# Kernel tuning notes

Hardware: AMD Instinct MI355X
Metric: run time of the kernel (lower is better)

Reference implementation:

```python
"""Hybrid bidirectional backbone for a diffusion / flow-matching generator over latent tokens.

Each of DEPTH layers (sandwich RMSNorm around every sub-layer, adaLN shift/scale/gate from SiLU(c)):
  1. half-step SwiGLU FFN (macaron, residual weight 1/2)
  2. parallel head-group token mixing: ONE combined input projection whose columns are
     partitioned among three mixers reading the same normalised input:
       - RG-LRU group (Griffin): centred width-4 depthwise conv, block-diagonal gates,
         forward + backward real-gated linear recurrences (separate gate/decay params), GeLU gate
       - GLA group: chunked gated linear attention with low-rank data-dependent key-dim decay,
         forward + backward (separate decay params), per-head RMSNorm, SiLU output gate
       - RWKV-7 group: token shift (2-D quad shift on the latent grid), data-dependent decay,
         generalised delta-rule matrix state, forward + backward (separate decay / in-context-rate
         params), GroupNorm, bonus term, sigmoid-LoRA output gate
     outputs concatenated over head groups -> ONE output projection
  3. half-step SwiGLU FFN (macaron, residual weight 1/2)
Context tokens run through the same weights, modulated by c_ctx, reading only context; each latent
scan (per mixer, per direction) starts from that direction's final context state.

Inputs: x (BATCH, SEQ, D_MODEL), c (BATCH, D_MODEL), ctx (BATCH, CTX_LEN, D_MODEL), c_ctx (D_MODEL,),
        plus per-layer parameters stacked on a leading DEPTH axis.
Output: latent stream (BATCH, SEQ, D_MODEL).
"""
import math, functools
import jax, jax.numpy as jnp
from jax import lax
import numpy as np

D_MODEL = 1024
BATCH = 8
SEQ = 4096
DEPTH = 4

CTX_LEN = 256
GRID_W = 64
D_FF = 2816
N_MOD = 9
NORM_EPS = 1e-6

RG_W = 256
RG_HEADS = 4
RG_BLK = RG_W // RG_HEADS
RG_CONV = 4
RG_C = 8.0

GLA_HEADS = 4
GLA_DK = 48
GLA_DV = 96
GLA_QK = GLA_HEADS * GLA_DK
GLA_W = GLA_HEADS * GLA_DV
GLA_RANK = 16
GLA_TAU = 16.0
GLA_CHUNK = 64

RW_HEADS = 6
RW_N = 64
RW_W = RW_HEADS * RW_N
RW_DECAY_LORA = 64
RW_AAA_LORA = 64
RW_GATE_LORA = 128
RW_GN_EPS = 64e-5

MIX_W = RG_W + GLA_W + RW_W

RG_SIZES = (RG_W, RG_W)
GLA_SIZES = (GLA_QK, GLA_QK, GLA_W, GLA_W, GLA_RANK, GLA_RANK)
RW_SIZES = (RW_W, RW_W, RW_W, RW_DECAY_LORA, RW_DECAY_LORA,
            RW_AAA_LORA, RW_AAA_LORA, RW_GATE_LORA)
RW_P = sum(RW_SIZES)
IN_SIZES = RG_SIZES + GLA_SIZES + (RW_P,)
P_IN = sum(IN_SIZES)


def split_cols(z, sizes):
    return jnp.split(z, [int(s) for s in np.cumsum(sizes)[:-1]], axis=-1)


def rms_norm(x, g, eps=NORM_EPS):
    xf = x.astype(jnp.float32)
    y = xf * lax.rsqrt(jnp.mean(xf * xf, axis=-1, keepdims=True) + eps)
    return (y * g.astype(jnp.float32)).astype(x.dtype)


def modulate(h, shift, scale):
    return h * (1 + scale) + shift


def adaln(cvec, w, b):
    m = jax.nn.silu(cvec) @ w + b
    return m.reshape(cvec.shape[:-1] + (N_MOD, D_MODEL))


def swiglu(h, w1, w3, w2):
    return (jax.nn.silu(h @ w1) * (h @ w3)) @ w2


def ffn_sublayer(h, shift, scale, gate, g_pre, g_post, w1, w3, w2):
    y = swiglu(modulate(rms_norm(h, g_pre), shift, scale), w1, w3, w2)
    return h + 0.5 * gate * rms_norm(y, g_post)


def grid_quad_shift(x, rows):
    B, T, C = x.shape
    g = x.reshape(B, rows, GRID_W, C // 4, 4)
    left = jnp.pad(g[:, :, :-1, :, 0], ((0, 0), (0, 0), (1, 0), (0, 0)))
    right = jnp.pad(g[:, :, 1:, :, 1], ((0, 0), (0, 0), (0, 1), (0, 0)))
    up = jnp.pad(g[:, :-1, :, :, 2], ((0, 0), (1, 0), (0, 0), (0, 0)))
    down = jnp.pad(g[:, 1:, :, :, 3], ((0, 0), (0, 1), (0, 0), (0, 0)))
    return jnp.stack([left, right, up, down], axis=-1).reshape(B, T, C)


def seq_bi_shift(x):
    B, T, C = x.shape
    g = x.reshape(B, T, C // 2, 2)
    prev = jnp.pad(g[:, :-1, :, 0], ((0, 0), (1, 0), (0, 0)))
    nxt = jnp.pad(g[:, 1:, :, 1], ((0, 0), (0, 1), (0, 0)))
    return jnp.stack([prev, nxt], axis=-1).reshape(B, T, C)


def depthwise_conv_centred(x, w, b):
    C = x.shape[-1]
    lo = RG_CONV // 2
    y = lax.conv_general_dilated(x, w[:, None, :].astype(x.dtype), window_strides=(1,),
                                 padding=[(lo, RG_CONV - 1 - lo)],
                                 dimension_numbers=('NWC', 'WIO', 'NWC'),
                                 feature_group_count=C)
    return y + b


def linear_scan(a, b, h0):
    b = b.at[:, 0].add(a[:, 0] * h0)
    def combine(l, r):
        return l[0] * r[0], r[0] * l[1] + r[1]
    _, h = lax.associative_scan(combine, (a, b), axis=1)
    return h


def rglru_direction(xc, ga_w, ga_b, gx_w, gx_b, lam, h0):
    B, T, _ = xc.shape
    xh = xc.reshape(B, T, RG_HEADS, RG_BLK)
    r = jax.nn.sigmoid(jnp.einsum('bthi,hij->bthj', xh, ga_w).reshape(B, T, RG_W) + ga_b)
    i = jax.nn.sigmoid(jnp.einsum('bthi,hij->bthj', xh, gx_w).reshape(B, T, RG_W) + gx_b)
    log_a = -RG_C * r * jax.nn.softplus(-lam)
    a = jnp.exp(log_a)
    mult = jnp.sqrt(-jnp.expm1(2.0 * log_a))
    return linear_scan(a, mult * (i * xc), h0)


def rglru_mixer(xb, gb, conv_w, conv_b, ga_w, ga_b, gx_w, gx_b, lam, h0_f, h0_b):
    xc = depthwise_conv_centred(xb, conv_w, conv_b)
    hf = rglru_direction(xc, ga_w[0], ga_b[0], gx_w[0], gx_b[0], lam[0], h0_f)
    hb = rglru_direction(jnp.flip(xc, 1), ga_w[1], ga_b[1], gx_w[1], gx_b[1], lam[1], h0_b)
    y = (hf + jnp.flip(hb, 1)) * jax.nn.gelu(gb)
    return y, (hf[:, -1], hb[:, -1])


def gla_chunked(q, k, v, log_a, S0):
    B, T, H, _ = q.shape
    DV = v.shape[-1]
    n = T // GLA_CHUNK
    def to_chunks(t):
        return t.reshape(B, n, GLA_CHUNK, H, t.shape[-1]).transpose(1, 0, 3, 2, 4)
    qc, kc, vc, gc = (to_chunks(t) for t in (q, k, v, log_a))
    causal = jnp.tril(jnp.ones((GLA_CHUNK, GLA_CHUNK), dtype=bool))

    def step(S, inp):
        qi, ki, vi, gi = inp
        bcum = jnp.cumsum(gi, axis=2)
        o_inter = jnp.einsum('bhcd,bhde->bhce', qi * jnp.exp(bcum), S)
        diff = bcum[:, :, :, None, :] - bcum[:, :, None, :, :]
        decay = jnp.exp(jnp.where(causal[:, :, None], diff, -jnp.inf))
        A = jnp.einsum('bhid,bhjd,bhijd->bhij', qi, ki, decay)
        o = o_inter + jnp.einsum('bhij,bhje->bhie', A, vi)
        b_last = bcum[:, :, -1:, :]
        S_new = (jnp.exp(b_last[:, :, 0, :])[..., None] * S
                 + jnp.einsum('bhcd,bhce->bhde', ki * jnp.exp(b_last - bcum), vi))
        return S_new, o

    S_fin, o = lax.scan(step, S0, (qc, kc, vc, gc))
    o = o.transpose(1, 0, 3, 2, 4).reshape(B, T, H, DV)
    return o, S_fin


def gla_mixer(q, k, v, og, al_f, al_b, alpha_w2, alpha_b, norm_w, S0_f, S0_b):
    B, T, _ = q.shape
    q = q.reshape(B, T, GLA_HEADS, GLA_DK) * (GLA_DK ** -0.5)
    k = k.reshape(B, T, GLA_HEADS, GLA_DK)
    v = v.reshape(B, T, GLA_HEADS, GLA_DV)
    def log_alpha(lr, w2, b):
        return (jax.nn.log_sigmoid(lr @ w2 + b) / GLA_TAU).reshape(B, T, GLA_HEADS, GLA_DK)
    o_f, S_f = gla_chunked(q, k, v, log_alpha(al_f, alpha_w2[0], alpha_b[0]), S0_f)
    flip = lambda t: jnp.flip(t, 1)
    o_b, S_b = gla_chunked(flip(q), flip(k), flip(v),
                           flip(log_alpha(al_b, alpha_w2[1], alpha_b[1])), S0_b)
    o = rms_norm(o_f + flip(o_b), norm_w)
    y = o.reshape(B, T, GLA_W) * jax.nn.silu(og)
    return y, (S_f, S_b)


def rwkv7_scan(r, w, k, v, a, b, S0):
    def step(S, inp):
        rt, wt, kt, vt, at, bt = inp
        sa = jnp.einsum('bhvk,bhk->bhv', S, at)
        S = S * wt[:, :, None, :] + sa[..., None] * bt[:, :, None, :] + vt[..., None] * kt[:, :, None, :]
        return S, jnp.einsum('bhvk,bhk->bhv', S, rt)
    xs = tuple(jnp.moveaxis(t, 1, 0) for t in (r, w, k, v, a, b))
    S_fin, y = lax.scan(step, S0, xs)
    return jnp.moveaxis(y, 0, 1), S_fin


def rwkv7_mixer(feats, shift_fn, mu, w0, w2, a0, a2, g2, k_k, k_a, r_k, ln_w, ln_b, S0_f, S0_b):
    feats = feats + mu * (shift_fn(feats) - feats)
    r, k, v, wl_f, wl_b, al_f, al_b, gl = split_cols(feats, RW_SIZES)
    B, T, _ = r.shape
    heads = lambda t: t.reshape(B, T, RW_HEADS, RW_N)
    kk = heads(k * k_k)
    kk = kk / jnp.maximum(jnp.linalg.norm(kk, axis=-1, keepdims=True), 1e-12)

    def direction(wl, al, d, S0, reverse):
        log_w = -jax.nn.softplus(-(w0[d] + jnp.tanh(wl) @ w2[d])) - 0.5
        decay = jnp.exp(-jnp.exp(log_w))
        a = jax.nn.sigmoid(a0[d] + al @ a2[d])
        kd = k * (1 + (a - 1) * k_a)
        ins = [heads(r), heads(decay), heads(kd), heads(v), -kk, kk * heads(a)]
        if reverse:
            ins = [jnp.flip(t, 1) for t in ins]
        y, S = rwkv7_scan(*ins, S0)
        if reverse:
            y = jnp.flip(y, 1)
        bonus = jnp.sum(heads(r) * heads(kd) * r_k, axis=-1, keepdims=True) * heads(v)
        return y, bonus, S

    y_f, bonus_f, S_f = direction(wl_f, al_f, 0, S0_f, False)
    y_b, bonus_b, S_b = direction(wl_b, al_b, 1, S0_b, True)
    y = y_f + y_b
    mean = jnp.mean(y, axis=-1, keepdims=True)
    var = jnp.mean(jnp.square(y - mean), axis=-1, keepdims=True)
    y = ((y - mean) * lax.rsqrt(var + RW_GN_EPS)).reshape(B, T, RW_W) * ln_w + ln_b
    y = y + (bonus_f + bonus_b).reshape(B, T, RW_W)
    g = jax.nn.sigmoid(gl) @ g2
    return y * g, (S_f, S_b)


def token_mixer(z, shift_fn, states, mp):
    z = z.astype(jnp.float32)
    xb, gb, q, k, v, og, al_f, al_b, rw = split_cols(z, IN_SIZES)
    y_rg, st_rg = rglru_mixer(xb, gb, mp['rg_conv_w'], mp['rg_conv_b'], mp['rg_gate_a_w'],
                              mp['rg_gate_a_b'], mp['rg_gate_x_w'], mp['rg_gate_x_b'],
                              mp['rg_lambda'], states[0], states[1])
    y_gla, st_gla = gla_mixer(q, k, v, og, al_f, al_b, mp['gla_alpha_w2'], mp['gla_alpha_b'],
                              mp['gla_norm'], states[2], states[3])
    y_rw, st_rw = rwkv7_mixer(rw, shift_fn, mp['rw_mu'], mp['rw_w0'], mp['rw_w2'], mp['rw_a0'],
                              mp['rw_a2'], mp['rw_g2'], mp['rw_k_k'], mp['rw_k_a'], mp['rw_r_k'],
                              mp['rw_ln_w'], mp['rw_ln_b'], states[4], states[5])
    y = jnp.concatenate([y_rg, y_gla, y_rw], axis=-1)
    return y, st_rg + st_gla + st_rw


def setup_inputs(seed: int = 0) -> dict:
    key = jax.random.key(seed)
    ks = iter(jax.random.split(key, 48))
    nrm = lambda shape, s: s * jax.random.normal(next(ks), shape, jnp.float32)
    uni = lambda shape, lo, hi: jax.random.uniform(next(ks), shape, jnp.float32, lo, hi)
    logit = lambda p: jnp.log(p) - jnp.log1p(-p)
    L, D = DEPTH, D_MODEL
    return {
        "x": nrm((BATCH, SEQ, D), 1.0),
        "c": nrm((BATCH, D), 1.0),
        "ctx": nrm((BATCH, CTX_LEN, D), 1.0),
        "c_ctx": nrm((D,), 1.0),
        "w_mod": nrm((L, D, N_MOD * D), 0.5 * D ** -0.5),
        "b_mod": nrm((L, N_MOD * D), 0.02),
        "norm_pre": 1.0 + nrm((L, 3, D), 0.02),
        "norm_post": 1.0 + nrm((L, 3, D), 0.02),
        "ffn_w1": nrm((L, 2, D, D_FF), D ** -0.5),
        "ffn_w3": nrm((L, 2, D, D_FF), D ** -0.5),
        "ffn_w2": nrm((L, 2, D_FF, D), D_FF ** -0.5),
        "w_in": nrm((L, D, P_IN), D ** -0.5),
        "w_out": nrm((L, MIX_W, D), MIX_W ** -0.5),
        "rg_conv_w": nrm((L, RG_CONV, RG_W), RG_CONV ** -0.5),
        "rg_conv_b": nrm((L, RG_W), 0.02),
        "rg_gate_a_w": nrm((L, 2, RG_HEADS, RG_BLK, RG_BLK), RG_BLK ** -0.5),
        "rg_gate_a_b": nrm((L, 2, RG_W), 0.02),
        "rg_gate_x_w": nrm((L, 2, RG_HEADS, RG_BLK, RG_BLK), RG_BLK ** -0.5),
        "rg_gate_x_b": nrm((L, 2, RG_W), 0.02),
        "rg_lambda": logit(uni((L, 2, RG_W), 0.9, 0.999)),
        "gla_alpha_w2": nrm((L, 2, GLA_RANK, GLA_QK), GLA_RANK ** -0.5),
        "gla_alpha_b": nrm((L, 2, GLA_QK), 0.1),
        "gla_norm": 1.0 + nrm((L, GLA_DV), 0.02),
        "rw_mu": uni((L, RW_P), 0.0, 1.0),
        "rw_w0": uni((L, 2, RW_W), -6.0, -1.0),
        "rw_w2": nrm((L, 2, RW_DECAY_LORA, RW_W), 0.5 * RW_DECAY_LORA ** -0.5),
        "rw_a0": nrm((L, 2, RW_W), 0.1),
        "rw_a2": nrm((L, 2, RW_AAA_LORA, RW_W), 0.5 * RW_AAA_LORA ** -0.5),
        "rw_g2": nrm((L, RW_GATE_LORA, RW_W), RW_GATE_LORA ** -0.5),
        "rw_k_k": 0.85 + nrm((L, RW_W), 0.02),
        "rw_k_a": 1.0 + nrm((L, RW_W), 0.02),
        "rw_r_k": nrm((L, RW_HEADS, RW_N), 0.1),
        "rw_ln_w": 1.0 + nrm((L, RW_W), 0.02),
        "rw_ln_b": nrm((L, RW_W), 0.02),
    }


def reference(x, c, ctx, c_ctx, w_mod, b_mod, norm_pre, norm_post, ffn_w1, ffn_w3, ffn_w2,
              w_in, w_out, rg_conv_w, rg_conv_b, rg_gate_a_w, rg_gate_a_b, rg_gate_x_w,
              rg_gate_x_b, rg_lambda, gla_alpha_w2, gla_alpha_b, gla_norm, rw_mu, rw_w0, rw_w2,
              rw_a0, rw_a2, rw_g2, rw_k_k, rw_k_a, rw_r_k, rw_ln_w, rw_ln_b):
    f32 = jnp.float32
    B = x.shape[0]
    rows = x.shape[1] // GRID_W
    lat_shift = functools.partial(grid_quad_shift, rows=rows)
    zero_states = ((jnp.zeros((B, RG_W), f32),) * 2
                   + (jnp.zeros((B, GLA_HEADS, GLA_DK, GLA_DV), f32),) * 2
                   + (jnp.zeros((B, RW_HEADS, RW_N, RW_N), f32),) * 2)
    h, hc = x, ctx
    for l in range(DEPTH):
        last = l == DEPTH - 1
        m_lat = jnp.moveaxis(adaln(c, w_mod[l], b_mod[l]), 1, 0)[:, :, None, :]
        m_ctx = adaln(c_ctx, w_mod[l], b_mod[l])
        mp = {
            'rg_conv_w': rg_conv_w[l], 'rg_conv_b': rg_conv_b[l],
            'rg_gate_a_w': rg_gate_a_w[l], 'rg_gate_a_b': rg_gate_a_b[l],
            'rg_gate_x_w': rg_gate_x_w[l], 'rg_gate_x_b': rg_gate_x_b[l],
            'rg_lambda': rg_lambda[l],
            'gla_alpha_w2': gla_alpha_w2[l], 'gla_alpha_b': gla_alpha_b[l], 'gla_norm': gla_norm[l],
            'rw_mu': rw_mu[l], 'rw_w0': rw_w0[l], 'rw_w2': rw_w2[l], 'rw_a0': rw_a0[l],
            'rw_a2': rw_a2[l], 'rw_g2': rw_g2[l], 'rw_k_k': rw_k_k[l], 'rw_k_a': rw_k_a[l],
            'rw_r_k': rw_r_k[l], 'rw_ln_w': rw_ln_w[l], 'rw_ln_b': rw_ln_b[l],
        }
        h = ffn_sublayer(h, m_lat[0], m_lat[1], m_lat[2], norm_pre[l, 0], norm_post[l, 0],
                         ffn_w1[l, 0], ffn_w3[l, 0], ffn_w2[l, 0])
        hc = ffn_sublayer(hc, m_ctx[0], m_ctx[1], m_ctx[2], norm_pre[l, 0], norm_post[l, 0],
                          ffn_w1[l, 0], ffn_w3[l, 0], ffn_w2[l, 0])
        zc = modulate(rms_norm(hc, norm_pre[l, 1]), m_ctx[3], m_ctx[4]) @ w_in[l]
        yc, ctx_states = token_mixer(zc, seq_bi_shift, zero_states, mp)
        z = modulate(rms_norm(h, norm_pre[l, 1]), m_lat[3], m_lat[4]) @ w_in[l]
        y, _ = token_mixer(z, lat_shift, ctx_states, mp)
        h = h + m_lat[5] * rms_norm(y.astype(h.dtype) @ w_out[l], norm_post[l, 1])
        h = ffn_sublayer(h, m_lat[6], m_lat[7], m_lat[8], norm_pre[l, 2], norm_post[l, 2],
                         ffn_w1[l, 1], ffn_w3[l, 1], ffn_w2[l, 1])
        if not last:
            hc = hc + m_ctx[5] * rms_norm(yc.astype(hc.dtype) @ w_out[l], norm_post[l, 1])
            hc = ffn_sublayer(hc, m_ctx[6], m_ctx[7], m_ctx[8], norm_pre[l, 2], norm_post[l, 2],
                              ffn_w1[l, 1], ffn_w3[l, 1], ffn_w2[l, 1])
    return h
```

## Files before the change

### kernel.hip

```cpp
#include <hip/hip_runtime.h>
#include <hip/hip_cooperative_groups.h>
#include <cstdio>
namespace cg = cooperative_groups;

typedef unsigned short u16;
using bf16x8 = __attribute__((ext_vector_type(8))) short;
using f32x4 = __attribute__((ext_vector_type(4))) float;

#define DEV __device__ __forceinline__

constexpr int NLAT = 32768, NCTXR = 2048, NT = 34816;
constexpr int DM = 1024, DFF = 2816, PIN = 3232, PINP = 3328;
constexpr int Z1W = 1696, Z2W = 1536;
constexpr int NTHREADS = 512;
constexpr size_t SMEM_BYTES = 131072;

constexpr size_t OFF_MOD = 0;
constexpr size_t SZ_MOD = 4ull * 9 * 9216 * 4;
constexpr size_t OFF_HC = OFF_MOD + SZ_MOD;
constexpr size_t SZ_HC = 2048ull * 1024 * 4;
constexpr size_t OFF_INVN = OFF_HC + SZ_HC;
constexpr size_t SZ_INVN = (size_t)NT * 8 * 4;
constexpr size_t OFF_WB = OFF_INVN + SZ_INVN;
constexpr size_t SZ_WB = 5632ull * 1024 * 2 + 1024ull * 2816 * 2;
constexpr size_t OFF_XN = OFF_WB + SZ_WB;
constexpr size_t SZ_XN = (size_t)NT * 1024 * 2;
constexpr size_t OFF_Y = OFF_XN + SZ_XN;
constexpr size_t SZ_Y = SZ_XN;
constexpr size_t OFF_AR = OFF_Y + SZ_Y;
constexpr size_t SZ_384 = (size_t)NT * 384 * 2;
constexpr size_t SZ_256 = (size_t)NT * 256 * 2;
constexpr size_t SZ_192 = (size_t)NT * 192 * 2;
constexpr size_t AR_Z1 = 0;
constexpr size_t AR_Z2 = AR_Z1 + (size_t)NT * Z1W * 2;
constexpr size_t AR_RWP = AR_Z2 + (size_t)NT * Z2W * 2;
constexpr size_t AR_LA = AR_RWP + 7 * SZ_384;
constexpr size_t SZ_AR = AR_LA + 2 * SZ_192;
constexpr size_t WS_TOTAL = OFF_AR + SZ_AR;
constexpr size_t WB_W13T = 0;
constexpr size_t WB_W2T = 5632ull * 1024 * 2;
constexpr size_t WB_WINT = 0;
constexpr size_t WB_WOUTT = WB_WINT + 3328ull * 1024 * 2;
constexpr size_t WB_RWW2T = WB_WOUTT + 1024ull * 1024 * 2;
constexpr size_t WB_RWA2T = WB_RWW2T + 2ull * 384 * 64 * 2;
constexpr size_t WB_RWG2T = WB_RWA2T + 2ull * 384 * 64 * 2;
constexpr size_t WB_RGGT = WB_RWG2T + 384ull * 128 * 2;
constexpr size_t WB_GLAT = WB_RGGT + 16ull * 64 * 64 * 2;

struct Params {
  const float *x, *c, *ctx, *c_ctx, *w_mod, *b_mod, *norm_pre, *norm_post, *ffn_w1, *ffn_w3, *ffn_w2, *w_in, *w_out,
      *rg_conv_w, *rg_conv_b, *rg_gate_a_w, *rg_gate_a_b, *rg_gate_x_w, *rg_gate_x_b, *rg_lambda,
      *gla_alpha_w2, *gla_alpha_b, *gla_norm, *rw_mu, *rw_w0, *rw_w2, *rw_a0, *rw_a2, *rw_g2, *rw_k_k, *rw_k_a,
      *rw_r_k, *rw_ln_w, *rw_ln_b;
  float* out;
  char* ws;
};

extern __shared__ __attribute__((aligned(16))) char g_smem[];

DEV const float* kparg(int off) {
  const char __attribute__((address_space(4)))* kp =
      (const char __attribute__((address_space(4)))*)__builtin_amdgcn_kernarg_segment_ptr();
  return *(const float* volatile const __attribute__((address_space(4)))*)(kp + off);
}
#define KP(name) kparg((int)__builtin_offsetof(Params, name))
#define KWS ((char*)kparg((int)__builtin_offsetof(Params, ws)))
#define KOUT ((float*)kparg((int)__builtin_offsetof(Params, out)))
struct PTag {};

DEV int my_tid() {
  int t = threadIdx.x;
  asm volatile("" : "+v"(t));
  return t;
}
DEV int my_bid() {
  int b = blockIdx.x;
  asm volatile("" : "+s"(b));
  return b;
}
DEV float bf2f(u16 u) { return __uint_as_float(((unsigned)u) << 16); }
DEV u16 f2bf(float f) {
  unsigned u = __float_as_uint(f);
  u += 0x7fffu + ((u >> 16) & 1u);
  return (u16)(u >> 16);
}
DEV unsigned pack2(float a, float b) { return (unsigned)f2bf(a) | ((unsigned)f2bf(b) << 16); }
DEV float lo2f(unsigned u) { return __uint_as_float(u << 16); }
DEV float hi2f(unsigned u) { return __uint_as_float(u & 0xffff0000u); }
DEV float wave_sum(float v) {
#pragma unroll
  for (int o = 32; o > 0; o >>= 1) v += __shfl_xor(v, o, 64);
  return v;
}
DEV float sigmoidf_(float x) { return __builtin_amdgcn_rcpf(1.f + __expf(-x)); }
DEV float siluf_(float x) { return x * __builtin_amdgcn_rcpf(1.f + __expf(-x)); }
DEV float tanhf_(float x) { return 1.f - 2.f * __builtin_amdgcn_rcpf(1.f + __expf(2.f * x)); }
DEV float log_sigmoidf_(float x) { return fminf(x, 0.f) - __logf(1.f + __expf(-fabsf(x))); }
template <int CTRL>
DEV float dpp_f(float x) {
  return __int_as_float(__builtin_amdgcn_update_dpp(0, __float_as_int(x), CTRL, 0xf, 0xf, true));
}
DEV float quad_sum(float x) {
  x += dpp_f<0xB1>(x);
  x += dpp_f<0x4E>(x);
  return x;
}
DEV float oct_sum(float x) {
  x = quad_sum(x);
  x += dpp_f<0x141>(x);
  return x;
}
DEV int seq_row(int b, int dir, int s) {
  if (s < 256) {
    int t = dir ? 255 - s : s;
    return NLAT + b * 256 + t;
  }
  int t = s - 256;
  t = dir ? 4095 - t : t;
  return b * 4096 + t;
}

DEV void phase_adaln(PTag p) {
  const int ltid = my_tid();
  const int lbid = my_bid();
  (void)ltid; (void)lbid;
  float* sc = (float*)g_smem;
  float* red = sc + 9 * 1024;
  float* mod = (float*)(KWS + OFF_MOD);
  const int tid = ltid;
  for (int i = tid; i < 9 * 1024; i += NTHREADS) {
    int m = i >> 10, k = i & 1023;
    float v = (m < 8) ? KP(c)[m * 1024 + k] : KP(c_ctx)[k];
    sc[i] = siluf_(v);
  }
  __syncthreads();
  for (int job = lbid; job < 256; job += gridDim.x) {
    int l = job >> 6, j0 = (job & 63) * 144;
    const float* W = KP(w_mod) + (size_t)l * 1024 * 9216;
    int cgp = tid % 36, ig = tid / 36;
    if (tid < 504) {
      float acc[9][4];
#pragma unroll
      for (int m = 0; m < 9; ++m)
#pragma unroll
        for (int q = 0; q < 4; ++q) acc[m][q] = 0.f;
#pragma unroll 4
      for (int i = ig; i < 1024; i += 14) {
        float4 w4 = *(const float4*)(W + (size_t)i * 9216 + j0 + cgp * 4);
#pragma unroll
        for (int m = 0; m < 9; ++m) {
          float s = sc[m * 1024 + i];
          acc[m][0] += s * w4.x;
          acc[m][1] += s * w4.y;
          acc[m][2] += s * w4.z;
          acc[m][3] += s * w4.w;
        }
      }
#pragma unroll
      for (int m = 0; m < 9; ++m)
#pragma unroll
        for (int q = 0; q < 4; ++q) red[(ig * 9 + m) * 144 + cgp * 4 + q] = acc[m][q];
    }
    __syncthreads();
    for (int o = tid; o < 9 * 144; o += NTHREADS) {
      int m = o / 144, cc = o % 144;
      float s = KP(b_mod)[l * 9216 + j0 + cc];
#pragma unroll
      for (int g = 0; g < 14; ++g) s += red[(g * 9 + m) * 144 + cc];
      mod[(size_t)(l * 9 + m) * 9216 + j0 + cc] = s;
    }
    __syncthreads();
  }
}

DEV void conv_job(const float* srcA, const float* srcB, int interleave, int ld, int Kvalid, int Nvalid, u16* dst,
                  int Kdst, int Ndst, int& tb) {
  const int ltid = my_tid();
  const int lbid = my_bid();
  (void)ltid; (void)lbid;
  float* tile = (float*)g_smem;
  const int tid = ltid;
  int tk = (Kdst + 63) / 64, nt = (Ndst / 64) * tk;
  int G = gridDim.x;
  int start = (((int)lbid - (tb % G)) % G + G) % G;
  for (int t = start; t < nt; t += G) {
    int nn0 = (t / tk) * 64, k0 = (t % tk) * 64;
    int nl = tid & 63, nn = nn0 + nl;
    const float* src;
    int col;
    bool nv;
    if (interleave) {
      int g = nn >> 5, w = nn & 31;
      col = g * 16 + (w & 15);
      src = (w < 16) ? srcA : srcB;
      nv = true;
    } else {
      col = nn;
      src = srcA;
      nv = nn < Nvalid;
    }
#pragma unroll
    for (int pass = 0; pass < 8; ++pass) {
      int kk = pass * 8 + (tid >> 6);
      int k = k0 + kk;
      float v = (nv && k < Kvalid) ? src[(size_t)k * ld + col] : 0.f;
      tile[nl * 65 + kk] = v;
    }
    __syncthreads();
    {
      int nl2 = tid >> 3, kc = tid & 7;
      int k = k0 + kc * 8;
      if (k < Kdst) {
        const float* tp = tile + nl2 * 65 + kc * 8;
        uint4 o;
        o.x = pack2(tp[0], tp[1]);
        o.y = pack2(tp[2], tp[3]);
        o.z = pack2(tp[4], tp[5]);
        o.w = pack2(tp[6], tp[7]);
        *(uint4*)(dst + (size_t)(nn0 + nl2) * Kdst + k) = o;
      }
    }
    __syncthreads();
  }
  tb += nt;
}

DEV void conv_ffn(PTag p, int l, int f) {
  int tb = 0;
  u16* wb = (u16*)(KWS + OFF_WB);
  size_t o13 = ((size_t)(l * 2 + f)) * 1024 * 2816;
  conv_job(KP(ffn_w1) + o13, KP(ffn_w3) + o13, 1, 2816, 1024, 5632, (u16*)((char*)wb + WB_W13T), 1024, 5632, tb);
  conv_job(KP(ffn_w2) + o13, nullptr, 0, 1024, 2816, 1024, (u16*)((char*)wb + WB_W2T), 2816, 1024, tb);
}
DEV void conv_mixer(PTag p, int l) {
  int tb = 0;
  char* wb = KWS + OFF_WB;
  conv_job(KP(w_in) + (size_t)l * 1024 * PIN, nullptr, 0, PIN, 1024, PIN, (u16*)(wb + WB_WINT), 1024, PINP, tb);
  conv_job(KP(w_out) + (size_t)l * 1024 * 1024, nullptr, 0, 1024, 1024, 1024, (u16*)(wb + WB_WOUTT), 1024, 1024, tb);
  for (int d = 0; d < 2; ++d) {
    conv_job(KP(rw_w2) + (size_t)(l * 2 + d) * 64 * 384, nullptr, 0, 384, 64, 384, (u16*)(wb + WB_RWW2T) + d * 384 * 64, 64,
             384, tb);
    conv_job(KP(rw_a2) + (size_t)(l * 2 + d) * 64 * 384, nullptr, 0, 384, 64, 384, (u16*)(wb + WB_RWA2T) + d * 384 * 64, 64,
             384, tb);
    conv_job(KP(gla_alpha_w2) + (size_t)(l * 2 + d) * 16 * 192, nullptr, 0, 192, 16, 192, (u16*)(wb + WB_GLAT) + d * 192 * 32,
             32, 192, tb);
    for (int h = 0; h < 4; ++h) {
      conv_job(KP(rg_gate_a_w) + (size_t)((l * 2 + d) * 4 + h) * 4096, nullptr, 0, 64, 64, 64,
               (u16*)(wb + WB_RGGT) + ((d * 2 + 0) * 4 + h) * 4096, 64, 64, tb);
      conv_job(KP(rg_gate_x_w) + (size_t)((l * 2 + d) * 4 + h) * 4096, nullptr, 0, 64, 64, 64,
               (u16*)(wb + WB_RGGT) + ((d * 2 + 1) * 4 + h) * 4096, 64, 64, tb);
    }
  }
  conv_job(KP(rw_g2) + (size_t)l * 128 * 384, nullptr, 0, 384, 128, 384, (u16*)(wb + WB_RWG2T), 128, 384, tb);
}

DEV void phase_rows(PTag p, int init, int has_y, const float* gpost, const float* mod_gate, float coef,
                    int has_next, const float* gpre, const float* mod_shift, const float* mod_scale, int Mrows) {
  const int ltid = my_tid();
  const int lbid = my_bid();
  (void)ltid; (void)lbid;
  const int lane = ltid & 63;
  const int gw = lbid * 8 + (ltid >> 6), nw = gridDim.x * 8;
  float* hc = (float*)(KWS + OFF_HC);
  const u16* Y = (const u16*)(KWS + OFF_Y);
  u16* XN = (u16*)(KWS + OFF_XN);
  for (int row = gw; row < Mrows; row += nw) {
    int m = row < NLAT ? (row >> 12) : 8;
    float* hp = row < NLAT ? KOUT + (size_t)row * 1024 : hc + (size_t)(row - NLAT) * 1024;
    float4 h[4];
    if (init) {
      const float* src = row < NLAT ? KP(x) + (size_t)row * 1024 : KP(ctx) + (size_t)(row - NLAT) * 1024;
#pragma unroll
      for (int i = 0; i < 4; ++i) h[i] = ((const float4*)src)[lane + 64 * i];
    } else {
#pragma unroll
      for (int i = 0; i < 4; ++i) h[i] = ((const float4*)hp)[lane + 64 * i];
    }
    if (has_y) {
      float4 y[4];
      float ss = 0.f;
#pragma unroll
      for (int i = 0; i < 4; ++i) {
        uint2 u = ((const uint2*)(Y + (size_t)row * 1024))[lane + 64 * i];
        y[i].x = lo2f(u.x); y[i].y = hi2f(u.x); y[i].z = lo2f(u.y); y[i].w = hi2f(u.y);
        ss += y[i].x * y[i].x + y[i].y * y[i].y + y[i].z * y[i].z + y[i].w * y[i].w;
      }
      ss = wave_sum(ss);
      float rs = rsqrtf(ss * (1.f / 1024.f) + 1e-6f) * coef;
#pragma unroll
      for (int i = 0; i < 4; ++i) {
        float4 g = ((const float4*)(mod_gate + (size_t)m * 9216))[lane + 64 * i];
        float4 gp = ((const float4*)gpost)[lane + 64 * i];
        h[i].x += g.x * (y[i].x * rs * gp.x);
        h[i].y += g.y * (y[i].y * rs * gp.y);
        h[i].z += g.z * (y[i].z * rs * gp.z);
        h[i].w += g.w * (y[i].w * rs * gp.w);
      }
    }
    if (init || has_y) {
#pragma unroll
      for (int i = 0; i < 4; ++i) ((float4*)hp)[lane + 64 * i] = h[i];
    }
    if (has_next) {
      float ss = 0.f;
#pragma unroll
      for (int i = 0; i < 4; ++i) ss += h[i].x * h[i].x + h[i].y * h[i].y + h[i].z * h[i].z + h[i].w * h[i].w;
      ss = wave_sum(ss);
      float rs = rsqrtf(ss * (1.f / 1024.f) + 1e-6f);
#pragma unroll
      for (int i = 0; i < 4; ++i) {
        float4 gp = ((const float4*)gpre)[lane + 64 * i];
        float4 sh = ((const float4*)(mod_shift + (size_t)m * 9216))[lane + 64 * i];
        float4 scl = ((const float4*)(mod_scale + (size_t)m * 9216))[lane + 64 * i];
        float a = (h[i].x * rs * gp.x) * (1.f + scl.x) + sh.x;
        float b = (h[i].y * rs * gp.y) * (1.f + scl.y) + sh.y;
        float c = (h[i].z * rs * gp.z) * (1.f + scl.z) + sh.z;
        float d = (h[i].w * rs * gp.w) * (1.f + scl.w) + sh.w;
        uint2 o;
        o.x = pack2(a, b);
        o.y = pack2(c, d);
        ((uint2*)(XN + (size_t)row * 1024))[lane + 64 * i] = o;
      }
    }
  }
}

constexpr int BM = 256, BK = 64, HALF = 128, HT = HALF * BK;
DEV int lds_byte(int r, int c) {
  int st = (r >> 4) * 2 + (c >> 5), rr = r & 15, cc = c & 31, ob = rr * 64 + cc * 2;
  return st * 1024 + (ob ^ (((ob >> 9) & 1) << 5));
}
DEV void stage_rc(int b, int& R, int& C) {
  int st = b / 1024, sb = b % 1024, swz = sb ^ (((sb >> 9) & 1) << 5);
  R = (st >> 1) * 16 + swz / 64;
  C = (st & 1) * 32 + (swz % 64) / 2;
}
enum { EPI_UP = 0, EPI_Y = 1, EPI_Z = 2 };

template <int K, int EPI>
DEV void gemm_phase(const u16* __restrict__ A, const u16* __restrict__ Bt, int M, int N, u16* __restrict__ O0,
                    u16* __restrict__ O1) {
  const int ltid = my_tid();
  const int lbid = my_bid();
  (void)ltid; (void)lbid;
  u16* shm = (u16*)g_smem;
#define SA(b, h) (shm + ((b) * 2 + (h)) * HT)
#define SB(b, h) (shm + (4 + (b) * 2 + (h)) * HT)
#define STAGE(P, GB, kc)                                                                                        \
  do {                                                                                                           \
    __builtin_amdgcn_global_load_lds((const unsigned*)((const char*)(GB) + vb0 + (kc) * (BK * 2)),              \
                                     (unsigned*)((char*)(P) + wbase), 16, 0, 0);                                 \
    __builtin_amdgcn_global_load_lds((const unsigned*)((const char*)(GB) + vb1 + (kc) * (BK * 2)),              \
                                     (unsigned*)((char*)(P) + wbase + 8192), 16, 0, 0);                          \
  } while (0)
#define LDA(dst, b, h)                                                                                 \
  for (int m = 0; m < 4; ++m)                                                                          \
    for (int k = 0; k < 2; ++k)                                                                        \
  dst[m][k] = *reinterpret_cast<const bf16x8*>(aBase + (((b) * 2 + (h)) * 16384 + m * 2048 + k * 1024))
#define LDB(dst, b, h)                                                                                 \
  for (int n = 0; n < 2; ++n)                                                                          \
    for (int k = 0; k < 2; ++k)                                                                        \
  dst[n][k] = *reinterpret_cast<const bf16x8*>(bBase + (((b) * 2 + (h)) * 16384 + n * 2048 + k * 1024))
#define MMA(ai, bj, At_, Bt_)                                                                          \
  do {                                                                                                 \
    __builtin_amdgcn_s_setprio(1);                                                                     \
    for (int m = 0; m < 4; ++m)                                                                        \
      for (int n = 0; n < 2; ++n)                                                                      \
        for (int k = 0; k < 2; ++k)                                                                    \
          acc[ai][bj][m][n] =                                                                          \
              __builtin_amdgcn_mfma_f32_16x16x32_bf16(At_[m][k], Bt_[n][k], acc[ai][bj][m][n], 0, 0, 0); \
    __builtin_amdgcn_s_setprio(0);                                                                     \
  } while (0)
#define WAIT_V(n) asm volatile("s_waitcnt vmcnt(" #n ")" ::: "memory")
#define WAIT_L(n) asm volatile("s_waitcnt lgkmcnt(" #n ")" ::: "memory")
#define BAR __builtin_amdgcn_s_barrier()
#define SCHED __builtin_amdgcn_sched_barrier(0)

  const int tid = ltid;
  const int tid16 = tid * 16;
  unsigned off0, off1;
  {
    int r, c;
    stage_rc(tid16, r, c);
    off0 = (unsigned)(r * K + c) * 2u;
    stage_rc(tid16 + 8192, r, c);
    off1 = (unsigned)(r * K + c) * 2u;
  }
  const int wbase = __builtin_amdgcn_readfirstlane(tid >> 6) * 1024;
  const int wid = tid >> 6, lane = tid & 63, wr = wid >> 2, wc = wid & 3, fr = lane & 15, fq = lane >> 4;
  const int nM = M / BM, nN = N / BM, nwg = nM * nN;
  constexpr int nt = K / BK;
  const int lo_ = lds_byte(fr, fq * 8);
  const char* aBase = (const char*)g_smem + wr * 8192 + lo_;
  const char* bBase = (const char*)g_smem + 65536 + wc * 4096 + lo_;
  constexpr int WGM = 8;
  for (int tix = lbid; tix < nwg; tix += gridDim.x) {
    int wgid = tix;
    {
      int q = nwg / 8, r = nwg % 8, xcd = wgid % 8, off = wgid / 8;
      wgid = (xcd < r ? xcd * (q + 1) : r * (q + 1) + (xcd - r) * q) + off;
    }
    int nig = WGM * nN, gid = wgid / nig, fm = gid * WGM, gsz = min(nM - fm, WGM);
    int pm = fm + ((wgid % nig) % gsz), pn = (wgid % nig) / gsz, brow = pm * BM, bcol = pn * BM;
    f32x4 acc[2][2][4][2];
#pragma unroll
    for (int a = 0; a < 2; ++a)
#pragma unroll
      for (int b = 0; b < 2; ++b)
#pragma unroll
        for (int m = 0; m < 4; ++m)
#pragma unroll
          for (int n = 0; n < 2; ++n) acc[a][b][m][n] = f32x4{0.f, 0.f, 0.f, 0.f};
    bf16x8 At[4][2], B0[2][2], B1[2][2];
    const u16* gA0 = A + (size_t)brow * K;
    const u16* gA1 = gA0 + (size_t)HALF * K;
    const u16* gB0 = Bt + (size_t)bcol * K;
    const u16* gB1 = gB0 + (size_t)HALF * K;
    unsigned vb0 = off0, vb1 = off1;
    STAGE(SB(0, 0), gB0, 0);
    STAGE(SA(0, 0), gA0, 0);
    STAGE(SB(0, 1), gB1, 0);
    STAGE(SA(0, 1), gA1, 0);
    if (wr == 1) BAR;
    WAIT_V(4);
    BAR;
    STAGE(SB(1, 0), gB0, 1);
    STAGE(SA(1, 0), gA0, 1);
    STAGE(SB(1, 1), gB1, 1);
    WAIT_V(6);
    BAR;
#pragma unroll 1
    for (int t = 0; t < nt - 2; t += 2, vb0 += 2 * BK * 2, vb1 += 2 * BK * 2) {
      LDB(B0, 0, 0); SCHED; LDA(At, 0, 0); STAGE(SA(1, 1), gA1, 1);
      WAIT_L(8); BAR; WAIT_L(0); MMA(0, 0, At, B0); BAR; SCHED;
      LDB(B1, 0, 1); STAGE(SB(0, 0), gB0, 2);
      BAR; WAIT_L(0); MMA(0, 1, At, B1); BAR;
      LDA(At, 0, 1); STAGE(SA(0, 0), gA0, 2);
      BAR; WAIT_L(0); MMA(1, 0, At, B0); BAR; SCHED;
      STAGE(SB(0, 1), gB1, 2);
      WAIT_V(6); BAR; MMA(1, 1, At, B1); BAR;
      LDB(B0, 1, 0); SCHED; LDA(At, 1, 0); STAGE(SA(0, 1), gA1, 2);
      WAIT_L(8); BAR; WAIT_L(0); MMA(0, 0, At, B0); BAR; SCHED;
      LDB(B1, 1, 1); STAGE(SB(1, 0), gB0, 3);
      BAR; WAIT_L(0); MMA(0, 1, At, B1); BAR;
      LDA(At, 1, 1); STAGE(SA(1, 0), gA0, 3);
      BAR; WAIT_L(0); MMA(1, 0, At, B0); BAR; SCHED;
      STAGE(SB(1, 1), gB1, 3);
      WAIT_V(6); BAR; MMA(1, 1, At, B1); BAR;
    }
    {
      LDB(B0, 0, 0); LDA(At, 0, 0); STAGE(SA(1, 1), gA1, 1);
      BAR; WAIT_L(0); MMA(0, 0, At, B0); BAR;
      LDB(B1, 0, 1); BAR; WAIT_L(0); MMA(0, 1, At, B1); BAR;
      LDA(At, 0, 1); WAIT_V(4); BAR; WAIT_L(0); MMA(1, 0, At, B0); MMA(1, 1, At, B1); BAR;
    }
    {
      LDB(B0, 1, 0); LDA(At, 1, 0); WAIT_V(2); BAR; WAIT_L(0); MMA(0, 0, At, B0); BAR;
      LDB(B1, 1, 1); WAIT_V(0); BAR; WAIT_L(0); MMA(0, 1, At, B1); BAR;
      LDA(At, 1, 1); BAR; WAIT_L(0); MMA(1, 0, At, B0); MMA(1, 1, At, B1); BAR;
    }
    if (wr == 0) BAR;
#pragma unroll
    for (int ai = 0; ai < 2; ++ai)
#pragma unroll
      for (int bj = 0; bj < 2; ++bj)
#pragma unroll
        for (int m = 0; m < 4; ++m) {
          int rowb = brow + ai * HALF + wr * 64 + m * 16 + fq * 4;
          if (EPI == EPI_UP) {
            int hcol = ((bcol + bj * HALF + wc * 32) >> 1) + fr;
#pragma unroll
            for (int j = 0; j < 4; ++j) {
              float a = acc[ai][bj][m][0][j], b = acc[ai][bj][m][1][j];
              O0[(size_t)(rowb + j) * DFF + hcol] = f2bf(siluf_(a) * b);
            }
          } else {
#pragma unroll
            for (int n = 0; n < 2; ++n) {
              int col = bcol + bj * HALF + wc * 32 + n * 16 + fr;
#pragma unroll
              for (int j = 0; j < 4; ++j) {
                float v = acc[ai][bj][m][n][j];
                if (EPI == EPI_Y) {
                  O0[(size_t)(rowb + j) * DM + col] = f2bf(v);
                } else {
                  if (col < Z1W) O0[(size_t)(rowb + j) * Z1W + col] = f2bf(v);
                  else if (col < PIN) O1[(size_t)(rowb + j) * Z2W + (col - Z1W)] = f2bf(v);
                }
              }
            }
          }
        }
  }
#undef SA
#undef SB
#undef STAGE
#undef LDA
#undef LDB
#undef MMA
}

DEV bf16x8 ld_frag_g(const u16* p) { return *reinterpret_cast<const bf16x8*>(p); }
DEV bf16x8 ld_frag_s(const u16* p) { return *reinterpret_cast<const bf16x8*>(p); }

constexpr int ALD = 392;
constexpr int XLD = 264;
constexpr int GLD = 40;

DEV void phase_prep(PTag p, int l) {
  const int ltid = my_tid();
  const int lbid = my_bid();
  (void)ltid; (void)lbid;
  const int tid = ltid, lane = tid & 63, wid = tid >> 6;
  const int fr = lane & 15, fq = lane >> 4;
  char* ar = KWS + OFF_AR;
  const u16* Z1 = (const u16*)(ar + AR_Z1);
  const u16* Z2 = (const u16*)(ar + AR_Z2);
  u16* RWP = (u16*)(ar + AR_RWP);
  u16* LA = (u16*)(ar + AR_LA);
  float* invn = (float*)(KWS + OFF_INVN);
  u16* Gout = (u16*)(KWS + OFF_Y);
  u16* RGP = (u16*)(KWS + OFF_XN);
  const char* wb = KWS + OFF_WB;
  u16* A_lds = (u16*)g_smem;
  u16* X_lds = (u16*)(g_smem + 50176);
  u16* Gl_lds = (u16*)(g_smem + 50176 + 33792);
  const float* mu = KP(rw_mu) + (size_t)l * 1536;
  const float* k_k = KP(rw_k_k) + (size_t)l * 384;

  for (int tile = lbid; tile < NT / 64; tile += gridDim.x) {
    const int r0 = tile * 64;
    const bool lat = r0 < NLAT;
    const int tpos0 = lat ? (r0 & 4095) : ((r0 - NLAT) & 255);
    const int seglen = lat ? 4096 : 256;
    for (int it = 0; it < 24; ++it) {
      int q = it * NTHREADS + tid;
      int i = q / 192, cc = q % 192, c0 = cc * 8;
      int row = r0 + i, tpos = tpos0 + i;
      const u16* zr = Z2 + (size_t)row * Z2W + c0;
      uint4 own = *(const uint4*)zr;
      uint4 z4 = {0u, 0u, 0u, 0u};
      uint4 n0 = z4, n1 = z4, n2 = z4, n3 = z4;
      if (lat) {
        int gcol = tpos & 63, grow = tpos >> 6;
        if (gcol > 0) n0 = *(const uint4*)(zr - Z2W);
        if (gcol < 63) n1 = *(const uint4*)(zr + Z2W);
        if (grow > 0) n2 = *(const uint4*)(zr - 64 * Z2W);
        if (grow < 63) n3 = *(const uint4*)(zr + 64 * Z2W);
      } else {
        if (tpos > 0) n0 = *(const uint4*)(zr - Z2W);
        if (tpos < 255) n1 = *(const uint4*)(zr + Z2W);
        n2 = n0;
        n3 = n1;
      }
      float4 mu0 = *(const float4*)(mu + c0), mu1 = *(const float4*)(mu + c0 + 4);
      float f[8];
      {
        float o0 = lo2f(own.x), o1 = hi2f(own.x), o2 = lo2f(own.y), o3 = hi2f(own.y);
        float o4 = lo2f(own.z), o5 = hi2f(own.z), o6 = lo2f(own.w), o7 = hi2f(own.w);
        float s0 = lo2f(n0.x), s1 = hi2f(n1.x), s2 = lo2f(n2.y), s3 = hi2f(n3.y);
        float s4 = lo2f(n0.z), s5 = hi2f(n1.z), s6 = lo2f(n2.w), s7 = hi2f(n3.w);
        f[0] = o0 + mu0.x * (s0 - o0);
        f[1] = o1 + mu0.y * (s1 - o1);
        f[2] = o2 + mu0.z * (s2 - o2);
        f[3] = o3 + mu0.w * (s3 - o3);
        f[4] = o4 + mu1.x * (s4 - o4);
        f[5] = o5 + mu1.y * (s5 - o5);
        f[6] = o6 + mu1.z * (s6 - o6);
        f[7] = o7 + mu1.w * (s7 - o7);
      }
      if (c0 < 1152) {
        int arr = c0 / 384, cin = c0 % 384;
        uint4 o;
        o.x = pack2(f[0], f[1]); o.y = pack2(f[2], f[3]); o.z = pack2(f[4], f[5]); o.w = pack2(f[6], f[7]);
        *(uint4*)(RWP + (size_t)arr * NT * 384 + (size_t)row * 384 + cin) = o;
        if (arr == 1) {
          float4 kk0 = *(const float4*)(k_k + cin), kk1 = *(const float4*)(k_k + cin + 4);
          float a0 = f[0] * kk0.x, a1 = f[1] * kk0.y, a2 = f[2] * kk0.z, a3 = f[3] * kk0.w;
          float a4 = f[4] * kk1.x, a5 = f[5] * kk1.y, a6 = f[6] * kk1.z, a7 = f[7] * kk1.w;
          float ss = a0 * a0 + a1 * a1 + a2 * a2 + a3 * a3 + a4 * a4 + a5 * a5 + a6 * a6 + a7 * a7;
          ss += __shfl_xor(ss, 1, 64);
          ss += __shfl_xor(ss, 2, 64);
          ss += __shfl_xor(ss, 4, 64);
          if ((lane & 7) == 0) invn[(size_t)row * 8 + (cin >> 6)] = 1.f / fmaxf(sqrtf(ss), 1e-12f);
        }
      } else {
        int cl = c0 - 1152;
        if (cl < 128) {
#pragma unroll
          for (int e = 0; e < 8; ++e) f[e] = tanhf_(f[e]);
        } else if (cl >= 256) {
#pragma unroll
          for (int e = 0; e < 8; ++e) f[e] = sigmoidf_(f[e]);
        }
        uint4 o;
        o.x = pack2(f[0], f[1]); o.y = pack2(f[2], f[3]); o.z = pack2(f[4], f[5]); o.w = pack2(f[6], f[7]);
        *(uint4*)(A_lds + i * ALD + cl) = o;
      }
    }
    {
      const float* cw = KP(rg_conv_w) + (size_t)l * 4 * 256;
      const float* cb = KP(rg_conv_b) + (size_t)l * 256;
      for (int it = 0; it < 4; ++it) {
        int q = it * NTHREADS + tid;
        int i = q >> 5, c0 = (q & 31) * 8;
        int row = r0 + i, tpos = tpos0 + i;
        float accv[8];
        {
          float4 b0 = *(const float4*)(cb + c0), b1 = *(const float4*)(cb + c0 + 4);
          accv[0] = b0.x; accv[1] = b0.y; accv[2] = b0.z; accv[3] = b0.w;
          accv[4] = b1.x; accv[5] = b1.y; accv[6] = b1.z; accv[7] = b1.w;
        }
#pragma unroll
        for (int j = 0; j < 4; ++j) {
          int tt = tpos + j - 2;
          if (tt >= 0 && tt < seglen) {
            uint4 xv = *(const uint4*)(Z1 + (size_t)(row + j - 2) * Z1W + c0);
            float4 w0 = *(const float4*)(cw + j * 256 + c0), w1 = *(const float4*)(cw + j * 256 + c0 + 4);
            accv[0] += w0.x * lo2f(xv.x); accv[1] += w0.y * hi2f(xv.x);
            accv[2] += w0.z * lo2f(xv.y); accv[3] += w0.w * hi2f(xv.y);
            accv[4] += w1.x * lo2f(xv.z); accv[5] += w1.y * hi2f(xv.z);
            accv[6] += w1.z * lo2f(xv.w); accv[7] += w1.w * hi2f(xv.w);
          }
        }
        uint4 o;
        o.x = pack2(accv[0], accv[1]); o.y = pack2(accv[2], accv[3]);
        o.z = pack2(accv[4], accv[5]); o.w = pack2(accv[6], accv[7]);
        *(uint4*)(X_lds + i * XLD + c0) = o;
      }
      {
        int q = tid;
        int i = q >> 3, d = (q >> 2) & 1, ch = q & 3;
        uint4 o = {0u, 0u, 0u, 0u};
        if (ch < 2) o = *(const uint4*)(Z1 + (size_t)(r0 + i) * Z1W + 1664 + d * 16 + ch * 8);
        *(uint4*)(Gl_lds + (d * 64 + i) * GLD + ch * 8) = o;
      }
    }
    __syncthreads();
    for (int u = wid; u < 120; u += 8) {
      int g = u / 24, ntile = u % 24, n0 = ntile * 16;
      int n = n0 + fr;
      int nc = n0 + fq * 4;
      f32x4 acc[4];
#pragma unroll
      for (int m = 0; m < 4; ++m) acc[m] = f32x4{0.f, 0.f, 0.f, 0.f};
      if (g < 4) {
        const u16* Bt = (const u16*)(wb + ((g < 2) ? WB_RWW2T : WB_RWA2T)) + (size_t)(g & 1) * 384 * 64;
        bf16x8 b0 = ld_frag_g(Bt + (size_t)n * 64 + fq * 8), b1 = ld_frag_g(Bt + (size_t)n * 64 + 32 + fq * 8);
#pragma unroll
        for (int m = 0; m < 4; ++m) {
          const u16* ap = A_lds + (m * 16 + fr) * ALD + g * 64 + fq * 8;
          acc[m] = __builtin_amdgcn_mfma_f32_16x16x32_bf16(b0, ld_frag_s(ap), acc[m], 0, 0, 0);
          acc[m] = __builtin_amdgcn_mfma_f32_16x16x32_bf16(b1, ld_frag_s(ap + 32), acc[m], 0, 0, 0);
        }
      } else {
        const u16* Bt = (const u16*)(wb + WB_RWG2T);
        bf16x8 b[4];
#pragma unroll
        for (int k = 0; k < 4; ++k) b[k] = ld_frag_g(Bt + (size_t)n * 128 + k * 32 + fq * 8);
#pragma unroll
        for (int m = 0; m < 4; ++m) {
          const u16* ap = A_lds + (m * 16 + fr) * ALD + 256 + fq * 8;
#pragma unroll
          for (int k = 0; k < 4; ++k)
            acc[m] = __builtin_amdgcn_mfma_f32_16x16x32_bf16(b[k], ld_frag_s(ap + k * 32), acc[m], 0, 0, 0);
        }
      }
      if (g < 2) {
        float4 w0v = *(const float4*)(KP(rw_w0) + (size_t)(l * 2 + g) * 384 + nc);
        u16* dst = RWP + (size_t)(3 + g) * NT * 384;
#pragma unroll
        for (int m = 0; m < 4; ++m) {
          int row = r0 + m * 16 + fr;
          uint2 o;
          o.x = pack2(sigmoidf_(w0v.x + acc[m][0]) * 0.60653066f, sigmoidf_(w0v.y + acc[m][1]) * 0.60653066f);
          o.y = pack2(sigmoidf_(w0v.z + acc[m][2]) * 0.60653066f, sigmoidf_(w0v.w + acc[m][3]) * 0.60653066f);
          *(uint2*)(dst + (size_t)row * 384 + nc) = o;
        }
      } else if (g < 4) {
        float4 a0v = *(const float4*)(KP(rw_a0) + (size_t)(l * 2 + (g - 2)) * 384 + nc);
        u16* dst = RWP + (size_t)(5 + (g - 2)) * NT * 384;
#pragma unroll
        for (int m = 0; m < 4; ++m) {
          int row = r0 + m * 16 + fr;
          uint2 o;
          o.x = pack2(sigmoidf_(a0v.x + acc[m][0]), sigmoidf_(a0v.y + acc[m][1]));
          o.y = pack2(sigmoidf_(a0v.z + acc[m][2]), sigmoidf_(a0v.w + acc[m][3]));
          *(uint2*)(dst + (size_t)row * 384 + nc) = o;
        }
      } else {
#pragma unroll
        for (int m = 0; m < 4; ++m) {
          int row = r0 + m * 16 + fr;
          uint2 o;
          o.x = pack2(acc[m][0], acc[m][1]);
          o.y = pack2(acc[m][2], acc[m][3]);
          *(uint2*)(Gout + (size_t)row * 384 + nc) = o;
        }
      }
    }
    for (int u = wid; u < 32; u += 8) {
      int d = u >> 4, hd = (u >> 2) & 3, ntile = u & 3;
      int nl = ntile * 16 + fr;
      int chc = hd * 64 + ntile * 16 + fq * 4;
      const u16* Ba = (const u16*)(wb + WB_RGGT) + (size_t)((d * 2 + 0) * 4 + hd) * 4096 + nl * 64;
      const u16* Bx = (const u16*)(wb + WB_RGGT) + (size_t)((d * 2 + 1) * 4 + hd) * 4096 + nl * 64;
      bf16x8 ba0 = ld_frag_g(Ba + fq * 8), ba1 = ld_frag_g(Ba + 32 + fq * 8);
      bf16x8 bx0 = ld_frag_g(Bx + fq * 8), bx1 = ld_frag_g(Bx + 32 + fq * 8);
      float4 gab = *(const float4*)(KP(rg_gate_a_b) + (size_t)(l * 2 + d) * 256 + chc);
      float4 gxb = *(const float4*)(KP(rg_gate_x_b) + (size_t)(l * 2 + d) * 256 + chc);
      float4 lam = *(const float4*)(KP(rg_lambda) + (size_t)(l * 2 + d) * 256 + chc);
      float spl[4] = {__logf(1.f + __expf(-lam.x)) * 8.f, __logf(1.f + __expf(-lam.y)) * 8.f,
                      __logf(1.f + __expf(-lam.z)) * 8.f, __logf(1.f + __expf(-lam.w)) * 8.f};
      float gabv[4] = {gab.x, gab.y, gab.z, gab.w}, gxbv[4] = {gxb.x, gxb.y, gxb.z, gxb.w};
      u16* dla = RGP + (size_t)(d * 2 + 0) * NT * 256;
      u16* dbx = RGP + (size_t)(d * 2 + 1) * NT * 256;
#pragma unroll
      for (int m = 0; m < 4; ++m) {
        const u16* ap = X_lds + (m * 16 + fr) * XLD + hd * 64 + fq * 8;
        bf16x8 a0 = ld_frag_s(ap), a1 = ld_frag_s(ap + 32);
        f32x4 ca = f32x4{0.f, 0.f, 0.f, 0.f}, cx = ca;
        ca = __builtin_amdgcn_mfma_f32_16x16x32_bf16(ba0, a0, ca, 0, 0, 0);
        ca = __builtin_amdgcn_mfma_f32_16x16x32_bf16(ba1, a1, ca, 0, 0, 0);
        cx = __builtin_amdgcn_mfma_f32_16x16x32_bf16(bx0, a0, cx, 0, 0, 0);
        cx = __builtin_amdgcn_mfma_f32_16x16x32_bf16(bx1, a1, cx, 0, 0, 0);
        int il = m * 16 + fr;
        int row = r0 + il;
        uint2 xcv = *(const uint2*)(X_lds + il * XLD + chc);
        float xc[4] = {lo2f(xcv.x), hi2f(xcv.x), lo2f(xcv.y), hi2f(xcv.y)};
        float la[4], bx[4];
#pragma unroll
        for (int j = 0; j < 4; ++j) {
          float r = sigmoidf_(ca[j] + gabv[j]), ig = sigmoidf_(cx[j] + gxbv[j]);
          float loga = -r * spl[j];
          float mult = __builtin_amdgcn_sqrtf(fmaxf(1.f - __expf(2.f * loga), 0.f));
          la[j] = loga;
          bx[j] = mult * ig * xc[j];
        }
        uint2 o;
        o.x = pack2(la[0], la[1]); o.y = pack2(la[2], la[3]);
        *(uint2*)(dla + (size_t)row * 256 + chc) = o;
        o.x = pack2(bx[0], bx[1]); o.y = pack2(bx[2], bx[3]);
        *(uint2*)(dbx + (size_t)row * 256 + chc) = o;
      }
    }
    for (int u = wid; u < 24; u += 8) {
      int d = u / 12, ntile = u % 12;
      int n = ntile * 16 + fr;
      int nc = ntile * 16 + fq * 4;
      const u16* Bt = (const u16*)(wb + WB_GLAT) + (size_t)d * 192 * 32;
      bf16x8 b0 = ld_frag_g(Bt + (size_t)n * 32 + fq * 8);
      float4 bb = *(const float4*)(KP(gla_alpha_b) + (size_t)(l * 2 + d) * 192 + nc);
      u16* dst = LA + (size_t)d * NT * 192;
#pragma unroll
      for (int m = 0; m < 4; ++m) {
        const u16* ap = Gl_lds + (d * 64 + m * 16 + fr) * GLD + fq * 8;
        f32x4 cacc = f32x4{0.f, 0.f, 0.f, 0.f};
        cacc = __builtin_amdgcn_mfma_f32_16x16x32_bf16(b0, ld_frag_s(ap), cacc, 0, 0, 0);
        int row = r0 + m * 16 + fr;
        uint2 o;
        o.x = pack2(log_sigmoidf_(cacc[0] + bb.x) * (1.f / 16.f), log_sigmoidf_(cacc[1] + bb.y) * (1.f / 16.f));
        o.y = pack2(log_sigmoidf_(cacc[2] + bb.z) * (1.f / 16.f), log_sigmoidf_(cacc[3] + bb.w) * (1.f / 16.f));
        *(uint2*)(dst + (size_t)row * 192 + nc) = o;
      }
    }
    __syncthreads();
  }
}

constexpr int TC = 32;
constexpr int NSTEP = 4352;
typedef float v2f __attribute__((ext_vector_type(2)));
DEV v2f pkfma(v2f a, v2f b, v2f c) { return __builtin_elementwise_fma(a, b, c); }
DEV float hex_sum(float x) {
  x = quad_sum(x);
  x += dpp_f<0x141>(x);
  x += dpp_f<0x140>(x);
  return x;
}

DEV void scan_rwkv(PTag p, int l, int task) {
  const int ltid = my_tid();
  const int tid = ltid, lane = tid & 63, w = tid >> 6;
  const int half = task & 1, sc = task >> 1;
  const int b = sc / 12, h = (sc % 12) >> 1, dir = sc & 1;
  char* ar = KWS + OFF_AR;
  const u16* RWP = (const u16*)(ar + AR_RWP);
  const u16* Rg = RWP, *Kg = RWP + (size_t)NT * 384, *Vg = RWP + (size_t)2 * NT * 384;
  const u16* Ug = RWP + (size_t)(3 + dir) * NT * 384, *Ag = RWP + (size_t)(5 + dir) * NT * 384;
  const float* invn = (const float*)(KWS + OFF_INVN);
  u16* Yd = (u16*)(ar + AR_Z2) + (size_t)dir * NT * 384;
  float* buf = (float*)g_smem;
  float* ybuf = buf + 2 * TC * 384;
  const int rl = lane >> 4, kg = lane & 15;
  const int lrow = w * 4 + rl;
  const int lstep = tid >> 4, lq = tid & 15;
  const int ce = h * 64 + lq * 4;
  float4 kkc = *(const float4*)(KP(rw_k_k) + (size_t)l * 384 + ce);
  float4 kac = *(const float4*)(KP(rw_k_a) + (size_t)l * 384 + ce);
  v2f S0 = {0.f, 0.f}, S1 = {0.f, 0.f};

  uint2 gr, gk, gv, gu, ga;
  float gin;
  auto issue = [&](int c) {
    int row = seq_row(b, dir, c * TC + lstep);
    size_t o = (size_t)row * 384 + ce;
    gr = *(const uint2*)(Rg + o);
    gk = *(const uint2*)(Kg + o);
    gv = *(const uint2*)(Vg + o);
    gu = *(const uint2*)(Ug + o);
    ga = *(const uint2*)(Ag + o);
    gin = invn[(size_t)row * 8 + h];
  };
  auto commit = [&](int c) {
    float* d = buf + (size_t)((c & 1) * TC + lstep) * 384 + lq * 4;
    float r0 = lo2f(gr.x), r1 = hi2f(gr.x), r2 = lo2f(gr.y), r3 = hi2f(gr.y);
    float k0 = lo2f(gk.x), k1 = hi2f(gk.x), k2 = lo2f(gk.y), k3 = hi2f(gk.y);
    float v0 = lo2f(gv.x), v1 = hi2f(gv.x), v2 = lo2f(gv.y), v3 = hi2f(gv.y);
    float u0 = lo2f(gu.x), u1 = hi2f(gu.x), u2 = lo2f(gu.y), u3 = hi2f(gu.y);
    float a0 = lo2f(ga.x), a1 = hi2f(ga.x), a2 = lo2f(ga.y), a3 = hi2f(ga.y);
    *(float4*)(d + 0) = make_float4(__expf(-u0), __expf(-u1), __expf(-u2), __expf(-u3));
    *(float4*)(d + 64) = make_float4(k0 * (1.f + (a0 - 1.f) * kac.x), k1 * (1.f + (a1 - 1.f) * kac.y),
                                     k2 * (1.f + (a2 - 1.f) * kac.z), k3 * (1.f + (a3 - 1.f) * kac.w));
    float q0 = k0 * kkc.x * gin, q1 = k1 * kkc.y * gin, q2 = k2 * kkc.z * gin, q3 = k3 * kkc.w * gin;
    *(float4*)(d + 128) = make_float4(-q0, -q1, -q2, -q3);
    *(float4*)(d + 192) = make_float4(q0 * a0, q1 * a1, q2 * a2, q3 * a3);
    *(float4*)(d + 256) = make_float4(r0, r1, r2, r3);
    *(float4*)(d + 320) = make_float4(v0, v1, v2, v3);
  };
  issue(0);
  commit(0);
  __syncthreads();
  constexpr int NCH = NSTEP / TC;
#pragma unroll 1
  for (int c = 0; c < NCH; ++c) {
    if (c + 1 < NCH) issue(c + 1);
    const float* cb = buf + (size_t)(c & 1) * TC * 384;
    float* yb = ybuf + (c & 1) * TC * 32;
#pragma unroll 4
    for (int s = 0; s < TC; ++s) {
      const float* sb = cb + s * 384 + kg * 4;
      float4 w4 = *(const float4*)(sb), k4 = *(const float4*)(sb + 64), a4 = *(const float4*)(sb + 128);
      float4 b4 = *(const float4*)(sb + 192), r4 = *(const float4*)(sb + 256);
      float vv = cb[s * 384 + 320 + half * 32 + lrow];
      v2f t = S0 * v2f{a4.x, a4.y};
      t = pkfma(S1, v2f{a4.z, a4.w}, t);
      float sa = hex_sum(t.x + t.y);
      v2f sa2 = {sa, sa}, vv2 = {vv, vv};
      S0 = pkfma(S0, v2f{w4.x, w4.y}, pkfma(sa2, v2f{b4.x, b4.y}, vv2 * v2f{k4.x, k4.y}));
      S1 = pkfma(S1, v2f{w4.z, w4.w}, pkfma(sa2, v2f{b4.z, b4.w}, vv2 * v2f{k4.z, k4.w}));
      v2f y2 = S0 * v2f{r4.x, r4.y};
      y2 = pkfma(S1, v2f{r4.z, r4.w}, y2);
      float y = hex_sum(y2.x + y2.y);
      if (kg == 0) yb[s * 32 + lrow] = y;
    }
    if (c + 1 < NCH) commit(c + 1);
    __syncthreads();
    if (lq < 8) {
      int row = seq_row(b, dir, c * TC + lstep);
      float4 yv = *(const float4*)(yb + lstep * 32 + lq * 4);
      uint2 o;
      o.x = pack2(yv.x, yv.y);
      o.y = pack2(yv.z, yv.w);
      *(uint2*)(Yd + (size_t)row * 384 + h * 64 + half * 32 + lq * 4) = o;
    }
  }
  __syncthreads();
}

DEV void scan_gla_rg(PTag p, int l, int task) {
  const int ltid = my_tid();
  const int tid = ltid, lane = tid & 63, w = tid >> 6;
  const int b = task >> 3, hd = (task >> 1) & 3, dir = task & 1;
  char* ar = KWS + OFF_AR;
  const u16* Z1 = (const u16*)(ar + AR_Z1);
  const u16* LAg = (const u16*)(ar + AR_LA) + (size_t)dir * NT * 192;
  u16* Od = (u16*)(ar + AR_Z2) + (size_t)(2 + dir) * NT * 384;
  const u16* RGP = (const u16*)(KWS + OFF_XN);
  const u16* RLA = RGP + (size_t)(dir * 2 + 0) * NT * 256;
  const u16* RBX = RGP + (size_t)(dir * 2 + 1) * NT * 256;
  u16* Hd = (u16*)(KWS + OFF_Y) + (size_t)NT * 384 + (size_t)dir * NT * 256;
  constexpr int GST = 288;
  float* buf = (float*)g_smem;
  float* obuf = buf + 2 * TC * GST;
  unsigned* rgbuf = (unsigned*)(obuf + 2 * TC * 96);
  u16* hbuf = (u16*)(rgbuf + 2 * TC * 64);
  const int el = lane >> 3, dg = lane & 7;
  const int c0 = w * 16 + el, c1 = c0 + 8;
  const int lstep = tid >> 4, lq = tid & 15;
  v2f S[2][3];
#pragma unroll
  for (int c = 0; c < 2; ++c)
#pragma unroll
    for (int j = 0; j < 3; ++j) S[c][j] = v2f{0.f, 0.f};
  float hst = 0.f;
  uint2 gq, gk, gl_, gv0, gv1, rla, rbx;
  auto issue = [&](int c) {
    int row = seq_row(b, dir, c * TC + lstep);
    const u16* zr = Z1 + (size_t)row * Z1W;
    uint2 z = {0u, 0u};
    gq = z; gk = z; gl_ = z; gv1 = z;
    if (lq < 12) {
      gq = *(const uint2*)(zr + 512 + hd * 48 + lq * 4);
      gk = *(const uint2*)(zr + 704 + hd * 48 + lq * 4);
      gl_ = *(const uint2*)(LAg + (size_t)row * 192 + hd * 48 + lq * 4);
    }
    gv0 = *(const uint2*)(zr + 896 + hd * 96 + lq * 4);
    if (lq < 8) gv1 = *(const uint2*)(zr + 896 + hd * 96 + 64 + lq * 4);
    rla = *(const uint2*)(RLA + (size_t)row * 256 + hd * 64 + lq * 4);
    rbx = *(const uint2*)(RBX + (size_t)row * 256 + hd * 64 + lq * 4);
  };
  auto commit = [&](int c) {
    float* d = buf + (size_t)((c & 1) * TC + lstep) * GST;
    const float qs = 0.14433756729740643f;
    if (lq < 12) {
      float av[4] = {__expf(lo2f(gl_.x)), __expf(hi2f(gl_.x)), __expf(lo2f(gl_.y)), __expf(hi2f(gl_.y))};
      float kv[4] = {lo2f(gk.x), hi2f(gk.x), lo2f(gk.y), hi2f(gk.y)};
      float qv[4] = {lo2f(gq.x) * qs, hi2f(gq.x) * qs, lo2f(gq.y) * qs, hi2f(gq.y) * qs};
#pragma unroll
      for (int e = 0; e < 4; ++e) {
        int dd = lq * 4 + e;
        int pos = (dd / 6) * 8 + (dd % 6);
        d[pos] = av[e];
        d[64 + pos] = kv[e];
        d[128 + pos] = qv[e];
      }
    }
    *(float4*)(d + 192 + lq * 4) = make_float4(lo2f(gv0.x), hi2f(gv0.x), lo2f(gv0.y), hi2f(gv0.y));
    if (lq < 8) *(float4*)(d + 192 + 64 + lq * 4) = make_float4(lo2f(gv1.x), hi2f(gv1.x), lo2f(gv1.y), hi2f(gv1.y));
    unsigned* rd = rgbuf + (size_t)((c & 1) * TC + lstep) * 64 + lq * 4;
    uint4 ro;
    ro.x = (rla.x & 0xffffu) | (rbx.x << 16);
    ro.y = (rla.x >> 16) | (rbx.x & 0xffff0000u);
    ro.z = (rla.y & 0xffffu) | (rbx.y << 16);
    ro.w = (rla.y >> 16) | (rbx.y & 0xffff0000u);
    *(uint4*)rd = ro;
  };
  issue(0);
  commit(0);
  __syncthreads();
  constexpr int NCH = NSTEP / TC;
#pragma unroll 1
  for (int c = 0; c < NCH; ++c) {
    if (c + 1 < NCH) issue(c + 1);
    const float* cb = buf + (size_t)(c & 1) * TC * GST;
    float* ob = obuf + (c & 1) * TC * 96;
    if (w < 6) {
#pragma unroll 4
      for (int s = 0; s < TC; ++s) {
        const float* sb = cb + s * GST + dg * 8;
        float4 a03 = *(const float4*)(sb);
        float2 a45 = *(const float2*)(sb + 4);
        float4 k03 = *(const float4*)(sb + 64);
        float2 k45 = *(const float2*)(sb + 68);
        float4 q03 = *(const float4*)(sb + 128);
        float2 q45 = *(const float2*)(sb + 132);
        float v0 = cb[s * GST + 192 + c0], v1 = cb[s * GST + 192 + c1];
        v2f al[3] = {v2f{a03.x, a03.y}, v2f{a03.z, a03.w}, v2f{a45.x, a45.y}};
        v2f kk[3] = {v2f{k03.x, k03.y}, v2f{k03.z, k03.w}, v2f{k45.x, k45.y}};
        v2f qq[3] = {v2f{q03.x, q03.y}, v2f{q03.z, q03.w}, v2f{q45.x, q45.y}};
        v2f vv0 = {v0, v0}, vv1 = {v1, v1};
#pragma unroll
        for (int j = 0; j < 3; ++j) {
          S[0][j] = pkfma(al[j], S[0][j], kk[j] * vv0);
          S[1][j] = pkfma(al[j], S[1][j], kk[j] * vv1);
        }
        v2f o0 = qq[0] * S[0][0], o1 = qq[0] * S[1][0];
        o0 = pkfma(qq[1], S[0][1], o0); o1 = pkfma(qq[1], S[1][1], o1);
        o0 = pkfma(qq[2], S[0][2], o0); o1 = pkfma(qq[2], S[1][2], o1);
        float r0 = oct_sum(o0.x + o0.y), r1 = oct_sum(o1.x + o1.y);
        if (dg == 0) {
          ob[s * 96 + c0] = r0;
          ob[s * 96 + c1] = r1;
        }
      }
    } else if (w == 6) {
      const unsigned* rb = rgbuf + (size_t)(c & 1) * TC * 64 + lane;
      u16* hb = hbuf + (size_t)(c & 1) * TC * 64 + lane;
#pragma unroll 8
      for (int s = 0; s < TC; ++s) {
        unsigned u = rb[s * 64];
        float a = __expf(lo2f(u));
        hst = fmaf(a, hst, hi2f(u));
        hb[s * 64] = f2bf(hst);
      }
    }
    if (c + 1 < NCH) commit(c + 1);
    __syncthreads();
    {
      int row = seq_row(b, dir, c * TC + lstep);
      u16* orow = Od + (size_t)row * 384 + hd * 96;
      float4 x0 = *(const float4*)(ob + lstep * 96 + lq * 4);
      uint2 o;
      o.x = pack2(x0.x, x0.y); o.y = pack2(x0.z, x0.w);
      *(uint2*)(orow + lq * 4) = o;
      if (lq < 8) {
        float4 x1 = *(const float4*)(ob + lstep * 96 + 64 + lq * 4);
        o.x = pack2(x1.x, x1.y); o.y = pack2(x1.z, x1.w);
        *(uint2*)(orow + 64 + lq * 4) = o;
      }
      uint2 hv = *(const uint2*)(hbuf + (size_t)((c & 1) * TC + lstep) * 64 + lq * 4);
      *(uint2*)(Hd + (size_t)row * 256 + hd * 64 + lq * 4) = hv;
    }
  }
  __syncthreads();
}

DEV void phase_scan(PTag p, int l) {
  const int lbid = my_bid();
  for (int task = lbid; task < 256; task += gridDim.x) {
    if (task < 192) scan_rwkv(p, l, task);
    else scan_gla_rg(p, l, task - 192);
  }
}

DEV float gelu_tanh(float x) {
  float u = 0.7978845608028654f * (x + 0.044715f * x * x * x);
  return 0.5f * x * (1.f + tanhf_(u));
}
DEV void phase_post(PTag p, int l) {
  const int ltid = my_tid();
  const int lbid = my_bid();
  (void)ltid; (void)lbid;
  const int lane = ltid & 63;
  const int gw = lbid * 8 + (ltid >> 6), nw = gridDim.x * 8;
  char* ar = KWS + OFF_AR;
  const u16* Z1 = (const u16*)(ar + AR_Z1);
  const u16* RWP = (const u16*)(ar + AR_RWP);
  const u16* RWY = (const u16*)(ar + AR_Z2);
  const u16* Gg = (const u16*)(KWS + OFF_Y);
  const u16* RGH = Gg + (size_t)NT * 384;
  u16* YM = (u16*)(KWS + OFF_XN);
  const float* gnorm = KP(gla_norm) + (size_t)l * 96;
  const float* r_k = KP(rw_r_k) + (size_t)l * 384;
  const float* k_a = KP(rw_k_a) + (size_t)l * 384;
  const float* ln_w = KP(rw_ln_w) + (size_t)l * 384;
  const float* ln_b = KP(rw_ln_b) + (size_t)l * 384;
  for (int row = gw; row < NT; row += nw) {
    {
      uint2 hf = *(const uint2*)(RGH + (size_t)row * 256 + lane * 4);
      uint2 hb = *(const uint2*)(RGH + (size_t)NT * 256 + (size_t)row * 256 + lane * 4);
      uint2 gb = *(const uint2*)(Z1 + (size_t)row * Z1W + 256 + lane * 4);
      float y0 = (lo2f(hf.x) + lo2f(hb.x)) * gelu_tanh(lo2f(gb.x));
      float y1 = (hi2f(hf.x) + hi2f(hb.x)) * gelu_tanh(hi2f(gb.x));
      float y2 = (lo2f(hf.y) + lo2f(hb.y)) * gelu_tanh(lo2f(gb.y));
      float y3 = (hi2f(hf.y) + hi2f(hb.y)) * gelu_tanh(hi2f(gb.y));
      uint2 o;
      o.x = pack2(y0, y1); o.y = pack2(y2, y3);
      *(uint2*)(YM + (size_t)row * 1024 + lane * 4) = o;
    }
    {
      const u16* of = RWY + (size_t)2 * NT * 384 + (size_t)row * 384;
      const u16* ob = RWY + (size_t)3 * NT * 384 + (size_t)row * 384;
      const u16* og = Z1 + (size_t)row * Z1W + 1280;
#pragma unroll
      for (int hd = 0; hd < 4; ++hd) {
        float v0 = bf2f(of[hd * 96 + lane]) + bf2f(ob[hd * 96 + lane]);
        float v1 = 0.f;
        if (lane < 32) v1 = bf2f(of[hd * 96 + 64 + lane]) + bf2f(ob[hd * 96 + 64 + lane]);
        float ss = wave_sum(v0 * v0 + v1 * v1);
        float rs = rsqrtf(ss * (1.f / 96.f) + 1e-6f);
        float g0 = bf2f(og[hd * 96 + lane]);
        YM[(size_t)row * 1024 + 256 + hd * 96 + lane] = f2bf(v0 * rs * gnorm[lane] * siluf_(g0));
        if (lane < 32) {
          float g1 = bf2f(og[hd * 96 + 64 + lane]);
          YM[(size_t)row * 1024 + 256 + hd * 96 + 64 + lane] = f2bf(v1 * rs * gnorm[64 + lane] * siluf_(g1));
        }
      }
    }
    {
      size_t ro = (size_t)row * 384;
#pragma unroll
      for (int j = 0; j < 6; ++j) {
        int idx = j * 64 + lane;
        float y = bf2f(RWY[ro + idx]) + bf2f(RWY[(size_t)NT * 384 + ro + idx]);
        float mean = wave_sum(y) * (1.f / 64.f);
        float dlt = y - mean;
        float var = wave_sum(dlt * dlt) * (1.f / 64.f);
        float yn = dlt * rsqrtf(var + 64e-5f) * ln_w[idx] + ln_b[idx];
        float r = bf2f(RWP[ro + idx]);
        float k = bf2f(RWP[(size_t)NT * 384 + ro + idx]);
        float v = bf2f(RWP[(size_t)2 * NT * 384 + ro + idx]);
        float af = bf2f(RWP[(size_t)5 * NT * 384 + ro + idx]);
        float ab = bf2f(RWP[(size_t)6 * NT * 384 + ro + idx]);
        float bon = wave_sum(r * k * r_k[idx] * (2.f + (af + ab - 2.f) * k_a[idx]));
        yn += bon * v;
        float g = bf2f(Gg[ro + idx]);
        YM[(size_t)row * 1024 + 640 + idx] = f2bf(yn * g);
      }
    }
  }
}

constexpr int NPHASES = 2 + 12 * 4;

DEV void run_phase(PTag p, int ph) {
  float* mod = (float*)(KWS + OFF_MOD);
  char* ws = KWS;
  u16* XN = (u16*)(ws + OFF_XN);
  u16* Yb = (u16*)(ws + OFF_Y);
  u16* U = (u16*)(ws + OFF_AR);
  if (ph == 0) {
    phase_adaln(p);
    __syncthreads();
    conv_ffn(p, 0, 0);
    return;
  }
  if (ph == 1) {
    phase_rows(p, 1, 0, nullptr, nullptr, 0.f, 1, KP(norm_pre) + 0, mod + 0 * 1024, mod + 1 * 1024, NT);
    return;
  }
  int q = ph - 2, l = q / 12, k = q % 12;
  const float* modl = mod + (size_t)l * 9 * 9216;
  const bool last = (l == 3);
  const int Mlate = last ? NLAT : NT;
  switch (k) {
    case 0:
      gemm_phase<1024, EPI_UP>(XN, (const u16*)(ws + OFF_WB + WB_W13T), NT, 5632, U, nullptr);
      break;
    case 1:
      gemm_phase<2816, EPI_Y>(U, (const u16*)(ws + OFF_WB + WB_W2T), NT, 1024, Yb, nullptr);
      break;
    case 2:
      phase_rows(p, 0, 1, KP(norm_post) + (size_t)(l * 3 + 0) * 1024, modl + 2 * 1024, 0.5f, 1,
                 KP(norm_pre) + (size_t)(l * 3 + 1) * 1024, modl + 3 * 1024, modl + 4 * 1024, NT);
      conv_mixer(p, l);
      break;
    case 3:
      gemm_phase<1024, EPI_Z>(XN, (const u16*)(ws + OFF_WB + WB_WINT), NT, PINP, (u16*)(ws + OFF_AR + AR_Z1),
                              (u16*)(ws + OFF_AR + AR_Z2));
      break;
    case 4:
      phase_prep(p, l);
      break;
    case 5:
      phase_scan(p, l);
      break;
    case 6:
      phase_post(p, l);
      break;
    case 7:
      gemm_phase<1024, EPI_Y>(XN, (const u16*)(ws + OFF_WB + WB_WOUTT), Mlate, 1024, Yb, nullptr);
      break;
    case 8:
      phase_rows(p, 0, 1, KP(norm_post) + (size_t)(l * 3 + 1) * 1024, modl + 5 * 1024, 1.0f, 1,
                 KP(norm_pre) + (size_t)(l * 3 + 2) * 1024, modl + 6 * 1024, modl + 7 * 1024, Mlate);
      conv_ffn(p, l, 1);
      break;
    case 9:
      gemm_phase<1024, EPI_UP>(XN, (const u16*)(ws + OFF_WB + WB_W13T), Mlate, 5632, U, nullptr);
      break;
    case 10:
      gemm_phase<2816, EPI_Y>(U, (const u16*)(ws + OFF_WB + WB_W2T), Mlate, 1024, Yb, nullptr);
      break;
    case 11:
      if (!last) {
        const float* modn = mod + (size_t)(l + 1) * 9 * 9216;
        phase_rows(p, 0, 1, KP(norm_post) + (size_t)(l * 3 + 2) * 1024, modl + 8 * 1024, 0.5f, 1,
                   KP(norm_pre) + (size_t)((l + 1) * 3 + 0) * 1024, modn + 0 * 1024, modn + 1 * 1024, NT);
        conv_ffn(p, l + 1, 0);
      } else {
        phase_rows(p, 0, 1, KP(norm_post) + (size_t)(l * 3 + 2) * 1024, modl + 8 * 1024, 0.5f, 0, nullptr, nullptr,
                   nullptr, NLAT);
      }
      break;
  }
}

#ifndef REP_SCAN
#define REP_SCAN 1
#endif
#ifndef REP_GEMM
#define REP_GEMM 1
#endif
#ifndef REP_PREP
#define REP_PREP 1
#endif
#ifndef REP_POST
#define REP_POST 1
#endif
DEV int phase_reps(int ph) {
  if (ph < 2) return 1;
  int k = (ph - 2) % 12;
  if (k == 5) return REP_SCAN;
  if (k == 4) return REP_PREP;
  if (k == 6) return REP_POST;
  if (k == 0 || k == 1 || k == 3 || k == 7 || k == 9 || k == 10) return REP_GEMM;
  return 1;
}
__global__ void __launch_bounds__(NTHREADS, 2) mega_kernel(Params params_, int ph_lo, int ph_hi) {
  PTag p;
  cg::grid_group grid = cg::this_grid();
  for (int ph = ph_lo; ph < ph_hi; ++ph) {
    const int reps = phase_reps(ph);
    for (int r = 0; r < reps; ++r) {
      if (ph > ph_lo || r > 0) grid.sync();
      run_phase(p, ph);
    }
  }
}

extern "C" void kernel_launch(void* const* d_in, const int* in_sizes, int n_in, void* d_out, int out_size, void* d_ws,
                              size_t ws_size, hipStream_t stream) {
  static int grid_blocks = 0;
  if (!grid_blocks) {
    int dev = 0, cus = 0, per_cu = 0;
    hipGetDevice(&dev);
    hipDeviceGetAttribute(&cus, hipDeviceAttributeMultiprocessorCount, dev);
    hipFuncSetAttribute((const void*)mega_kernel, hipFuncAttributeMaxDynamicSharedMemorySize, (int)SMEM_BYTES);
    hipOccupancyMaxActiveBlocksPerMultiprocessor(&per_cu, mega_kernel, NTHREADS, SMEM_BYTES);
    if (per_cu < 1) per_cu = 1;
    grid_blocks = cus * per_cu;
    if (ws_size < WS_TOTAL) fprintf(stderr, "workspace too small: %zu < %zu\n", ws_size, (size_t)WS_TOTAL);
  }
  Params p{};
  const float** pp = (const float**)&p;
  for (int i = 0; i < 34; ++i) pp[i] = (const float*)d_in[i];
  p.out = (float*)d_out;
  p.ws = (char*)d_ws;
#ifdef MULTI_LAUNCH
  for (int ph = 0; ph < NPHASES; ++ph) {
    hipLaunchKernelGGL(mega_kernel, dim3(grid_blocks), dim3(NTHREADS), SMEM_BYTES, stream, p, ph, ph + 1);
  }
#else
  int lo = 0, hi = NPHASES;
  void* args[] = {&p, &lo, &hi};
  hipError_t e = hipLaunchCooperativeKernel((const void*)mega_kernel, dim3(grid_blocks), dim3(NTHREADS), args,
                                            SMEM_BYTES, stream);
  if (e != hipSuccess) fprintf(stderr, "cooperative launch failed: %s (grid %d)\n", hipGetErrorString(e), grid_blocks);
#endif
}
```

Baseline: 15.45 ms.

## Batch loads across row phases, DPP reductions, and restructure RWKV/GLA scan inner loops

Replaces the shuffle-based wave_sum with a DPP and readlane reduction. The row-norm, prep token-shift and post phases now issue all global loads up front, two rows or four iterations at a time, to raise memory-level parallelism. The RWKV and GLA/RG-LRU scan loops are reworked: padded LDS stride, two rows per lane group, software-prefetched operands and a fully preloaded RG-LRU recurrence. It also adds a probe mode switch for the scan phase that defaults to off. More live registers may lower occupancy or cause spills.

Measured after the change: 13.03 ms. 1.19x faster.

```diff
diff --git a/kernel.hip b/kernel.hip
--- a/kernel.hip
+++ b/kernel.hip
@@ -2,6 +2,7 @@
 #include <hip/hip_cooperative_groups.h>
 #include <cstdio>
 namespace cg = cooperative_groups;
+#define SCAN_PROBE_MODE 0
 
 typedef unsigned short u16;
 using bf16x8 = __attribute__((ext_vector_type(8))) short;
@@ -87,11 +88,7 @@
 DEV unsigned pack2(float a, float b) { return (unsigned)f2bf(a) | ((unsigned)f2bf(b) << 16); }
 DEV float lo2f(unsigned u) { return __uint_as_float(u << 16); }
 DEV float hi2f(unsigned u) { return __uint_as_float(u & 0xffff0000u); }
-DEV float wave_sum(float v) {
-#pragma unroll
-  for (int o = 32; o > 0; o >>= 1) v += __shfl_xor(v, o, 64);
-  return v;
-}
+DEV float wave_sum(float v);
 DEV float sigmoidf_(float x) { return __builtin_amdgcn_rcpf(1.f + __expf(-x)); }
 DEV float siluf_(float x) { return x * __builtin_amdgcn_rcpf(1.f + __expf(-x)); }
 DEV float tanhf_(float x) { return 1.f - 2.f * __builtin_amdgcn_rcpf(1.f + __expf(2.f * x)); }
@@ -109,6 +106,16 @@
   x = quad_sum(x);
   x += dpp_f<0x141>(x);
   return x;
+}
+DEV float wave_sum(float x) {
+  x = quad_sum(x);
+  x += dpp_f<0x141>(x);
+  x += dpp_f<0x140>(x);
+  float r0 = __int_as_float(__builtin_amdgcn_readlane(__float_as_int(x), 0));
+  float r1 = __int_as_float(__builtin_amdgcn_readlane(__float_as_int(x), 16));
+  float r2 = __int_as_float(__builtin_amdgcn_readlane(__float_as_int(x), 32));
+  float r3 = __int_as_float(__builtin_amdgcn_readlane(__float_as_int(x), 48));
+  return (r0 + r1) + (r2 + r3);
 }
 DEV int seq_row(int b, int dir, int s) {
   if (s < 256) {
@@ -258,68 +265,101 @@
                     int has_next, const float* gpre, const float* mod_shift, const float* mod_scale, int Mrows) {
   const int ltid = my_tid();
   const int lbid = my_bid();
-  (void)ltid; (void)lbid;
   const int lane = ltid & 63;
   const int gw = lbid * 8 + (ltid >> 6), nw = gridDim.x * 8;
   float* hc = (float*)(KWS + OFF_HC);
   const u16* Y = (const u16*)(KWS + OFF_Y);
   u16* XN = (u16*)(KWS + OFF_XN);
-  for (int row = gw; row < Mrows; row += nw) {
-    int m = row < NLAT ? (row >> 12) : 8;
-    float* hp = row < NLAT ? KOUT + (size_t)row * 1024 : hc + (size_t)(row - NLAT) * 1024;
-    float4 h[4];
-    if (init) {
-      const float* src = row < NLAT ? KP(x) + (size_t)row * 1024 : KP(ctx) + (size_t)(row - NLAT) * 1024;
-#pragma unroll
-      for (int i = 0; i < 4; ++i) h[i] = ((const float4*)src)[lane + 64 * i];
-    } else {
-#pragma unroll
-      for (int i = 0; i < 4; ++i) h[i] = ((const float4*)hp)[lane + 64 * i];
-    }
-    if (has_y) {
-      float4 y[4];
-      float ss = 0.f;
-#pragma unroll
-      for (int i = 0; i < 4; ++i) {
-        uint2 u = ((const uint2*)(Y + (size_t)row * 1024))[lane + 64 * i];
-        y[i].x = lo2f(u.x); y[i].y = hi2f(u.x); y[i].z = lo2f(u.y); y[i].w = hi2f(u.y);
-        ss += y[i].x * y[i].x + y[i].y * y[i].y + y[i].z * y[i].z + y[i].w * y[i].w;
-      }
-      ss = wave_sum(ss);
-      float rs = rsqrtf(ss * (1.f / 1024.f) + 1e-6f) * coef;
-#pragma unroll
-      for (int i = 0; i < 4; ++i) {
-        float4 g = ((const float4*)(mod_gate + (size_t)m * 9216))[lane + 64 * i];
-        float4 gp = ((const float4*)gpost)[lane + 64 * i];
-        h[i].x += g.x * (y[i].x * rs * gp.x);
-        h[i].y += g.y * (y[i].y * rs * gp.y);
-        h[i].z += g.z * (y[i].z * rs * gp.z);
-        h[i].w += g.w * (y[i].w * rs * gp.w);
-      }
-    }
-    if (init || has_y) {
-#pragma unroll
-      for (int i = 0; i < 4; ++i) ((float4*)hp)[lane + 64 * i] = h[i];
-    }
-    if (has_next) {
-      float ss = 0.f;
-#pragma unroll
-      for (int i = 0; i < 4; ++i) ss += h[i].x * h[i].x + h[i].y * h[i].y + h[i].z * h[i].z + h[i].w * h[i].w;
-      ss = wave_sum(ss);
-      float rs = rsqrtf(ss * (1.f / 1024.f) + 1e-6f);
-#pragma unroll
-      for (int i = 0; i < 4; ++i) {
-        float4 gp = ((const float4*)gpre)[lane + 64 * i];
-        float4 sh = ((const float4*)(mod_shift + (size_t)m * 9216))[lane + 64 * i];
-        float4 scl = ((const float4*)(mod_scale + (size_t)m * 9216))[lane + 64 * i];
-        float a = (h[i].x * rs * gp.x) * (1.f + scl.x) + sh.x;
-        float b = (h[i].y * rs * gp.y) * (1.f + scl.y) + sh.y;
-        float c = (h[i].z * rs * gp.z) * (1.f + scl.z) + sh.z;
-        float d = (h[i].w * rs * gp.w) * (1.f + scl.w) + sh.w;
-        uint2 o;
-        o.x = pack2(a, b);
-        o.y = pack2(c, d);
-        ((uint2*)(XN + (size_t)row * 1024))[lane + 64 * i] = o;
+  float* outp = KOUT;
+  const float* xin = KP(x);
+  const float* cin = KP(ctx);
+  float4 gpo[4], gpr[4];
+#pragma unroll
+  for (int i = 0; i < 4; ++i) {
+    gpo[i] = has_y ? ((const float4*)gpost)[lane + 64 * i] : make_float4(0.f, 0.f, 0.f, 0.f);
+    gpr[i] = has_next ? ((const float4*)gpre)[lane + 64 * i] : make_float4(0.f, 0.f, 0.f, 0.f);
+  }
+  for (int row0 = gw; row0 < Mrows; row0 += 2 * nw) {
+    float4 h[2][4], g[2][4], sh[2][4], sc[2][4];
+    uint2 yr[2][4];
+    bool valid[2];
+    float* hp[2];
+    int rows[2];
+#pragma unroll
+    for (int r = 0; r < 2; ++r) {
+      int row = row0 + r * nw;
+      valid[r] = row < Mrows;
+      if (!valid[r]) row = row0;
+      rows[r] = row;
+      int m = row < NLAT ? (row >> 12) : 8;
+      hp[r] = row < NLAT ? outp + (size_t)row * 1024 : hc + (size_t)(row - NLAT) * 1024;
+      const float* src = hp[r];
+      if (init) src = row < NLAT ? xin + (size_t)row * 1024 : cin + (size_t)(row - NLAT) * 1024;
+#pragma unroll
+      for (int i = 0; i < 4; ++i) h[r][i] = ((const float4*)src)[lane + 64 * i];
+      if (has_y) {
+#pragma unroll
+        for (int i = 0; i < 4; ++i) {
+          yr[r][i] = ((const uint2*)(Y + (size_t)row * 1024))[lane + 64 * i];
+          g[r][i] = ((const float4*)(mod_gate + (size_t)m * 9216))[lane + 64 * i];
+        }
+      }
+      if (has_next) {
+#pragma unroll
+        for (int i = 0; i < 4; ++i) {
+          sh[r][i] = ((const float4*)(mod_shift + (size_t)m * 9216))[lane + 64 * i];
+          sc[r][i] = ((const float4*)(mod_scale + (size_t)m * 9216))[lane + 64 * i];
+        }
+      }
+    }
+#pragma unroll
+    for (int r = 0; r < 2; ++r) {
+      if (has_y) {
+        float4 y[4];
+        float ss = 0.f;
+#pragma unroll
+        for (int i = 0; i < 4; ++i) {
+          uint2 u = yr[r][i];
+          y[i].x = lo2f(u.x); y[i].y = hi2f(u.x); y[i].z = lo2f(u.y); y[i].w = hi2f(u.y);
+          ss += y[i].x * y[i].x + y[i].y * y[i].y + y[i].z * y[i].z + y[i].w * y[i].w;
+        }
+        ss = wave_sum(ss);
+        float rs = rsqrtf(ss * (1.f / 1024.f) + 1e-6f) * coef;
+#pragma unroll
+        for (int i = 0; i < 4; ++i) {
+          h[r][i].x += g[r][i].x * (y[i].x * rs * gpo[i].x);
+          h[r][i].y += g[r][i].y * (y[i].y * rs * gpo[i].y);
+          h[r][i].z += g[r][i].z * (y[i].z * rs * gpo[i].z);
+          h[r][i].w += g[r][i].w * (y[i].w * rs * gpo[i].w);
+        }
+      }
+    }
+#pragma unroll
+    for (int r = 0; r < 2; ++r) {
+      if ((init || has_y) && valid[r]) {
+#pragma unroll
+        for (int i = 0; i < 4; ++i) ((float4*)hp[r])[lane + 64 * i] = h[r][i];
+      }
+      if (has_next) {
+        float ss = 0.f;
+#pragma unroll
+        for (int i = 0; i < 4; ++i)
+          ss += h[r][i].x * h[r][i].x + h[r][i].y * h[r][i].y + h[r][i].z * h[r][i].z + h[r][i].w * h[r][i].w;
+        ss = wave_sum(ss);
+        float rs = rsqrtf(ss * (1.f / 1024.f) + 1e-6f);
+        if (valid[r]) {
+#pragma unroll
+          for (int i = 0; i < 4; ++i) {
+            float a = (h[r][i].x * rs * gpr[i].x) * (1.f + sc[r][i].x) + sh[r][i].x;
+            float b = (h[r][i].y * rs * gpr[i].y) * (1.f + sc[r][i].y) + sh[r][i].y;
+            float c = (h[r][i].z * rs * gpr[i].z) * (1.f + sc[r][i].z) + sh[r][i].z;
+            float d = (h[r][i].w * rs * gpr[i].w) * (1.f + sc[r][i].w) + sh[r][i].w;
+            uint2 o;
+            o.x = pack2(a, b);
+            o.y = pack2(c, d);
+            ((uint2*)(XN + (size_t)rows[r] * 1024))[lane + 64 * i] = o;
+          }
+        }
       }
     }
   }
@@ -533,69 +573,77 @@
     const bool lat = r0 < NLAT;
     const int tpos0 = lat ? (r0 & 4095) : ((r0 - NLAT) & 255);
     const int seglen = lat ? 4096 : 256;
-    for (int it = 0; it < 24; ++it) {
-      int q = it * NTHREADS + tid;
-      int i = q / 192, cc = q % 192, c0 = cc * 8;
-      int row = r0 + i, tpos = tpos0 + i;
-      const u16* zr = Z2 + (size_t)row * Z2W + c0;
-      uint4 own = *(const uint4*)zr;
-      uint4 z4 = {0u, 0u, 0u, 0u};
-      uint4 n0 = z4, n1 = z4, n2 = z4, n3 = z4;
-      if (lat) {
-        int gcol = tpos & 63, grow = tpos >> 6;
-        if (gcol > 0) n0 = *(const uint4*)(zr - Z2W);
-        if (gcol < 63) n1 = *(const uint4*)(zr + Z2W);
-        if (grow > 0) n2 = *(const uint4*)(zr - 64 * Z2W);
-        if (grow < 63) n3 = *(const uint4*)(zr + 64 * Z2W);
-      } else {
-        if (tpos > 0) n0 = *(const uint4*)(zr - Z2W);
-        if (tpos < 255) n1 = *(const uint4*)(zr + Z2W);
-        n2 = n0;
-        n3 = n1;
-      }
-      float4 mu0 = *(const float4*)(mu + c0), mu1 = *(const float4*)(mu + c0 + 4);
-      float f[8];
-      {
-        float o0 = lo2f(own.x), o1 = hi2f(own.x), o2 = lo2f(own.y), o3 = hi2f(own.y);
-        float o4 = lo2f(own.z), o5 = hi2f(own.z), o6 = lo2f(own.w), o7 = hi2f(own.w);
-        float s0 = lo2f(n0.x), s1 = hi2f(n1.x), s2 = lo2f(n2.y), s3 = hi2f(n3.y);
-        float s4 = lo2f(n0.z), s5 = hi2f(n1.z), s6 = lo2f(n2.w), s7 = hi2f(n3.w);
-        f[0] = o0 + mu0.x * (s0 - o0);
-        f[1] = o1 + mu0.y * (s1 - o1);
-        f[2] = o2 + mu0.z * (s2 - o2);
-        f[3] = o3 + mu0.w * (s3 - o3);
-        f[4] = o4 + mu1.x * (s4 - o4);
-        f[5] = o5 + mu1.y * (s5 - o5);
-        f[6] = o6 + mu1.z * (s6 - o6);
-        f[7] = o7 + mu1.w * (s7 - o7);
-      }
-      if (c0 < 1152) {
-        int arr = c0 / 384, cin = c0 % 384;
-        uint4 o;
-        o.x = pack2(f[0], f[1]); o.y = pack2(f[2], f[3]); o.z = pack2(f[4], f[5]); o.w = pack2(f[6], f[7]);
-        *(uint4*)(RWP + (size_t)arr * NT * 384 + (size_t)row * 384 + cin) = o;
-        if (arr == 1) {
-          float4 kk0 = *(const float4*)(k_k + cin), kk1 = *(const float4*)(k_k + cin + 4);
-          float a0 = f[0] * kk0.x, a1 = f[1] * kk0.y, a2 = f[2] * kk0.z, a3 = f[3] * kk0.w;
-          float a4 = f[4] * kk1.x, a5 = f[5] * kk1.y, a6 = f[6] * kk1.z, a7 = f[7] * kk1.w;
-          float ss = a0 * a0 + a1 * a1 + a2 * a2 + a3 * a3 + a4 * a4 + a5 * a5 + a6 * a6 + a7 * a7;
-          ss += __shfl_xor(ss, 1, 64);
-          ss += __shfl_xor(ss, 2, 64);
-          ss += __shfl_xor(ss, 4, 64);
-          if ((lane & 7) == 0) invn[(size_t)row * 8 + (cin >> 6)] = 1.f / fmaxf(sqrtf(ss), 1e-12f);
-        }
-      } else {
-        int cl = c0 - 1152;
-        if (cl < 128) {
-#pragma unroll
-          for (int e = 0; e < 8; ++e) f[e] = tanhf_(f[e]);
-        } else if (cl >= 256) {
-#pragma unroll
-          for (int e = 0; e < 8; ++e) f[e] = sigmoidf_(f[e]);
-        }
-        uint4 o;
-        o.x = pack2(f[0], f[1]); o.y = pack2(f[2], f[3]); o.z = pack2(f[4], f[5]); o.w = pack2(f[6], f[7]);
-        *(uint4*)(A_lds + i * ALD + cl) = o;
+    for (int it0 = 0; it0 < 24; it0 += 4) {
+      uint4 own[4], n0[4], n1[4], n2[4], n3[4];
+#pragma unroll
+      for (int b4 = 0; b4 < 4; ++b4) {
+        int q = (it0 + b4) * NTHREADS + tid;
+        int i = q / 192, cc = q % 192, c0 = cc * 8;
+        int row = r0 + i, tpos = tpos0 + i;
+        const u16* zr = Z2 + (size_t)row * Z2W + c0;
+        uint4 z4 = {0u, 0u, 0u, 0u};
+        own[b4] = *(const uint4*)zr;
+        n0[b4] = z4; n1[b4] = z4; n2[b4] = z4; n3[b4] = z4;
+        if (lat) {
+          int gcol = tpos & 63, grow = tpos >> 6;
+          if (gcol > 0) n0[b4] = *(const uint4*)(zr - Z2W);
+          if (gcol < 63) n1[b4] = *(const uint4*)(zr + Z2W);
+          if (grow > 0) n2[b4] = *(const uint4*)(zr - 64 * Z2W);
+          if (grow < 63) n3[b4] = *(const uint4*)(zr + 64 * Z2W);
+        } else {
+          if (tpos > 0) n0[b4] = *(const uint4*)(zr - Z2W);
+          if (tpos < 255) n1[b4] = *(const uint4*)(zr + Z2W);
+          n2[b4] = n0[b4];
+          n3[b4] = n1[b4];
+        }
+      }
+#pragma unroll
+      for (int b4 = 0; b4 < 4; ++b4) {
+        int q = (it0 + b4) * NTHREADS + tid;
+        int i = q / 192, cc = q % 192, c0 = cc * 8;
+        int row = r0 + i;
+        float4 mu0 = *(const float4*)(mu + c0), mu1 = *(const float4*)(mu + c0 + 4);
+        float f[8];
+        {
+          float o0 = lo2f(own[b4].x), o1 = hi2f(own[b4].x), o2 = lo2f(own[b4].y), o3 = hi2f(own[b4].y);
+          float o4 = lo2f(own[b4].z), o5 = hi2f(own[b4].z), o6 = lo2f(own[b4].w), o7 = hi2f(own[b4].w);
+          float s0 = lo2f(n0[b4].x), s1 = hi2f(n1[b4].x), s2 = lo2f(n2[b4].y), s3 = hi2f(n3[b4].y);
+          float s4 = lo2f(n0[b4].z), s5 = hi2f(n1[b4].z), s6 = lo2f(n2[b4].w), s7 = hi2f(n3[b4].w);
+          f[0] = o0 + mu0.x * (s0 - o0);
+          f[1] = o1 + mu0.y * (s1 - o1);
+          f[2] = o2 + mu0.z * (s2 - o2);
+          f[3] = o3 + mu0.w * (s3 - o3);
+          f[4] = o4 + mu1.x * (s4 - o4);
+          f[5] = o5 + mu1.y * (s5 - o5);
+          f[6] = o6 + mu1.z * (s6 - o6);
+          f[7] = o7 + mu1.w * (s7 - o7);
+        }
+        if (c0 < 1152) {
+          int arr = c0 / 384, cin = c0 % 384;
+          uint4 o;
+          o.x = pack2(f[0], f[1]); o.y = pack2(f[2], f[3]); o.z = pack2(f[4], f[5]); o.w = pack2(f[6], f[7]);
+          *(uint4*)(RWP + (size_t)arr * NT * 384 + (size_t)row * 384 + cin) = o;
+          if (arr == 1) {
+            float4 kk0 = *(const float4*)(k_k + cin), kk1 = *(const float4*)(k_k + cin + 4);
+            float a0 = f[0] * kk0.x, a1 = f[1] * kk0.y, a2 = f[2] * kk0.z, a3 = f[3] * kk0.w;
+            float a4 = f[4] * kk1.x, a5 = f[5] * kk1.y, a6 = f[6] * kk1.z, a7 = f[7] * kk1.w;
+            float ss = a0 * a0 + a1 * a1 + a2 * a2 + a3 * a3 + a4 * a4 + a5 * a5 + a6 * a6 + a7 * a7;
+            ss = oct_sum(ss);
+            if ((lane & 7) == 0) invn[(size_t)row * 8 + (cin >> 6)] = 1.f / fmaxf(sqrtf(ss), 1e-12f);
+          }
+        } else {
+          int cl = c0 - 1152;
+          if (cl < 128) {
+#pragma unroll
+            for (int e = 0; e < 8; ++e) f[e] = tanhf_(f[e]);
+          } else if (cl >= 256) {
+#pragma unroll
+            for (int e = 0; e < 8; ++e) f[e] = sigmoidf_(f[e]);
+          }
+          uint4 o;
+          o.x = pack2(f[0], f[1]); o.y = pack2(f[2], f[3]); o.z = pack2(f[4], f[5]); o.w = pack2(f[6], f[7]);
+          *(uint4*)(A_lds + i * ALD + cl) = o;
+        }
       }
     }
     {
@@ -778,7 +826,15 @@
   x += dpp_f<0x140>(x);
   return x;
 }
-
+DEV void hex_sum2(float& x, float& y) {
+  x += dpp_f<0xB1>(x); y += dpp_f<0xB1>(y);
+  x += dpp_f<0x4E>(x); y += dpp_f<0x4E>(y);
+  x += dpp_f<0x141>(x); y += dpp_f<0x141>(y);
+  x += dpp_f<0x140>(x); y += dpp_f<0x140>(y);
+}
+
+constexpr int RST = 392;
+struct RwOps { float4 w, k, a, b, wr; float2 vv; float2 sc; };
 DEV void scan_rwkv(PTag p, int l, int task) {
   const int ltid = my_tid();
   const int tid = ltid, lane = tid & 63, w = tid >> 6;
@@ -791,14 +847,14 @@
   const float* invn = (const float*)(KWS + OFF_INVN);
   u16* Yd = (u16*)(ar + AR_Z2) + (size_t)dir * NT * 384;
   float* buf = (float*)g_smem;
-  float* ybuf = buf + 2 * TC * 384;
+  float* ybuf = buf + 2 * TC * RST;
   const int rl = lane >> 4, kg = lane & 15;
-  const int lrow = w * 4 + rl;
+  const int lrow = w * 8 + rl * 2;
   const int lstep = tid >> 4, lq = tid & 15;
   const int ce = h * 64 + lq * 4;
   float4 kkc = *(const float4*)(KP(rw_k_k) + (size_t)l * 384 + ce);
   float4 kac = *(const float4*)(KP(rw_k_a) + (size_t)l * 384 + ce);
-  v2f S0 = {0.f, 0.f}, S1 = {0.f, 0.f};
+  v2f S0 = {0.f, 0.f}, S1 = {0.f, 0.f}, T0 = {0.f, 0.f}, T1 = {0.f, 0.f};
 
   uint2 gr, gk, gv, gu, ga;
   float gin;
@@ -812,49 +868,81 @@
     ga = *(const uint2*)(Ag + o);
     gin = invn[(size_t)row * 8 + h];
   };
-  auto commit = [&](int c) {
-    float* d = buf + (size_t)((c & 1) * TC + lstep) * 384 + lq * 4;
+  auto commit = [&](int c, int) {
+    float* d = buf + (size_t)((c & 1) * TC + lstep) * RST;
     float r0 = lo2f(gr.x), r1 = hi2f(gr.x), r2 = lo2f(gr.y), r3 = hi2f(gr.y);
     float k0 = lo2f(gk.x), k1 = hi2f(gk.x), k2 = lo2f(gk.y), k3 = hi2f(gk.y);
     float v0 = lo2f(gv.x), v1 = hi2f(gv.x), v2 = lo2f(gv.y), v3 = hi2f(gv.y);
     float u0 = lo2f(gu.x), u1 = hi2f(gu.x), u2 = lo2f(gu.y), u3 = hi2f(gu.y);
     float a0 = lo2f(ga.x), a1 = hi2f(ga.x), a2 = lo2f(ga.y), a3 = hi2f(ga.y);
-    *(float4*)(d + 0) = make_float4(__expf(-u0), __expf(-u1), __expf(-u2), __expf(-u3));
-    *(float4*)(d + 64) = make_float4(k0 * (1.f + (a0 - 1.f) * kac.x), k1 * (1.f + (a1 - 1.f) * kac.y),
-                                     k2 * (1.f + (a2 - 1.f) * kac.z), k3 * (1.f + (a3 - 1.f) * kac.w));
+    float w0 = __expf(-u0), w1 = __expf(-u1), w2 = __expf(-u2), w3 = __expf(-u3);
+    float d0 = k0 * (1.f + (a0 - 1.f) * kac.x), d1 = k1 * (1.f + (a1 - 1.f) * kac.y);
+    float d2 = k2 * (1.f + (a2 - 1.f) * kac.z), d3 = k3 * (1.f + (a3 - 1.f) * kac.w);
     float q0 = k0 * kkc.x * gin, q1 = k1 * kkc.y * gin, q2 = k2 * kkc.z * gin, q3 = k3 * kkc.w * gin;
-    *(float4*)(d + 128) = make_float4(-q0, -q1, -q2, -q3);
-    *(float4*)(d + 192) = make_float4(q0 * a0, q1 * a1, q2 * a2, q3 * a3);
-    *(float4*)(d + 256) = make_float4(r0, r1, r2, r3);
-    *(float4*)(d + 320) = make_float4(v0, v1, v2, v3);
+    float b0 = q0 * a0, b1 = q1 * a1, b2 = q2 * a2, b3 = q3 * a3;
+    *(float4*)(d + lq * 4) = make_float4(w0, w1, w2, w3);
+    *(float4*)(d + 64 + lq * 4) = make_float4(d0, d1, d2, d3);
+    *(float4*)(d + 128 + lq * 4) = make_float4(-q0, -q1, -q2, -q3);
+    *(float4*)(d + 192 + lq * 4) = make_float4(b0, b1, b2, b3);
+    *(float4*)(d + 256 + lq * 4) = make_float4(w0 * r0, w1 * r1, w2 * r2, w3 * r3);
+    *(float4*)(d + 320 + lq * 4) = make_float4(v0, v1, v2, v3);
+    float br = b0 * r0 + b1 * r1 + b2 * r2 + b3 * r3;
+    float kr = d0 * r0 + d1 * r1 + d2 * r2 + d3 * r3;
+    hex_sum2(br, kr);
+    if (lq == 0) *(float2*)(d + 384) = make_float2(br, kr);
   };
   issue(0);
-  commit(0);
+  commit(0, 0);
   __syncthreads();
   constexpr int NCH = NSTEP / TC;
 #pragma unroll 1
   for (int c = 0; c < NCH; ++c) {
-    if (c + 1 < NCH) issue(c + 1);
-    const float* cb = buf + (size_t)(c & 1) * TC * 384;
+    const int cn = (c + 1 < NCH) ? c + 1 : c;
+    issue(cn);
+    const float* cb = buf + (size_t)(c & 1) * TC * RST;
     float* yb = ybuf + (c & 1) * TC * 32;
+    if (w < 4) {
+      auto ld = [&](int s) {
+        RwOps o;
+        const float* sb = cb + s * RST + kg * 4;
+        o.w = *(const float4*)(sb);
+        o.k = *(const float4*)(sb + 64);
+        o.a = *(const float4*)(sb + 128);
+        o.b = *(const float4*)(sb + 192);
+        o.wr = *(const float4*)(sb + 256);
+        o.vv = *(const float2*)(cb + s * RST + 320 + half * 32 + lrow);
+        o.sc = *(const float2*)(cb + s * RST + 384);
+        return o;
+      };
+      RwOps cur = ld(0);
 #pragma unroll 4
-    for (int s = 0; s < TC; ++s) {
-      const float* sb = cb + s * 384 + kg * 4;
-      float4 w4 = *(const float4*)(sb), k4 = *(const float4*)(sb + 64), a4 = *(const float4*)(sb + 128);
-      float4 b4 = *(const float4*)(sb + 192), r4 = *(const float4*)(sb + 256);
-      float vv = cb[s * 384 + 320 + half * 32 + lrow];
-      v2f t = S0 * v2f{a4.x, a4.y};
-      t = pkfma(S1, v2f{a4.z, a4.w}, t);
-      float sa = hex_sum(t.x + t.y);
-      v2f sa2 = {sa, sa}, vv2 = {vv, vv};
-      S0 = pkfma(S0, v2f{w4.x, w4.y}, pkfma(sa2, v2f{b4.x, b4.y}, vv2 * v2f{k4.x, k4.y}));
-      S1 = pkfma(S1, v2f{w4.z, w4.w}, pkfma(sa2, v2f{b4.z, b4.w}, vv2 * v2f{k4.z, k4.w}));
-      v2f y2 = S0 * v2f{r4.x, r4.y};
-      y2 = pkfma(S1, v2f{r4.z, r4.w}, y2);
-      float y = hex_sum(y2.x + y2.y);
-      if (kg == 0) yb[s * 32 + lrow] = y;
-    }
-    if (c + 1 < NCH) commit(c + 1);
+      for (int s = 0; s < TC; ++s) {
+        RwOps nxt = ld((s + 1) & (TC - 1));
+        v2f a01 = {cur.a.x, cur.a.y}, a23 = {cur.a.z, cur.a.w};
+        v2f r01 = {cur.wr.x, cur.wr.y}, r23 = {cur.wr.z, cur.wr.w};
+        v2f t1 = S0 * a01, t2 = S0 * r01, u1 = T0 * a01, u2 = T0 * r01;
+        t1 = pkfma(S1, a23, t1);
+        t2 = pkfma(S1, r23, t2);
+        u1 = pkfma(T1, a23, u1);
+        u2 = pkfma(T1, r23, u2);
+        float sa = t1.x + t1.y, yy = t2.x + t2.y, sb_ = u1.x + u1.y, yz = u2.x + u2.y;
+        hex_sum2(sa, sb_);
+        hex_sum2(yy, yz);
+        v2f w01 = {cur.w.x, cur.w.y}, w23 = {cur.w.z, cur.w.w};
+        v2f b01 = {cur.b.x, cur.b.y}, b23 = {cur.b.z, cur.b.w};
+        v2f k01 = {cur.k.x, cur.k.y}, k23 = {cur.k.z, cur.k.w};
+        v2f sa2 = {sa, sa}, sb2 = {sb_, sb_}, va2 = {cur.vv.x, cur.vv.x}, vb2 = {cur.vv.y, cur.vv.y};
+        S0 = pkfma(S0, w01, pkfma(sa2, b01, va2 * k01));
+        S1 = pkfma(S1, w23, pkfma(sa2, b23, va2 * k23));
+        T0 = pkfma(T0, w01, pkfma(sb2, b01, vb2 * k01));
+        T1 = pkfma(T1, w23, pkfma(sb2, b23, vb2 * k23));
+        yy = fmaf(sa, cur.sc.x, fmaf(cur.vv.x, cur.sc.y, yy));
+        yz = fmaf(sb_, cur.sc.x, fmaf(cur.vv.y, cur.sc.y, yz));
+        *(float2*)(yb + s * 32 + lrow) = make_float2(yy, yz);
+        cur = nxt;
+      }
+    }
+    commit(c + 1, cn);
     __syncthreads();
     if (lq < 8) {
       int row = seq_row(b, dir, c * TC + lstep);
@@ -868,6 +956,8 @@
   __syncthreads();
 }
 
+constexpr int GST = 288;
+struct GlOps { float4 a03, k03, q03; float2 a45, k45, q45; float v0, v1, v2; };
 DEV void scan_gla_rg(PTag p, int l, int task) {
   const int ltid = my_tid();
   const int tid = ltid, lane = tid & 63, w = tid >> 6;
@@ -880,17 +970,16 @@
   const u16* RLA = RGP + (size_t)(dir * 2 + 0) * NT * 256;
   const u16* RBX = RGP + (size_t)(dir * 2 + 1) * NT * 256;
   u16* Hd = (u16*)(KWS + OFF_Y) + (size_t)NT * 384 + (size_t)dir * NT * 256;
-  constexpr int GST = 288;
   float* buf = (float*)g_smem;
   float* obuf = buf + 2 * TC * GST;
   unsigned* rgbuf = (unsigned*)(obuf + 2 * TC * 96);
   u16* hbuf = (u16*)(rgbuf + 2 * TC * 64);
   const int el = lane >> 3, dg = lane & 7;
-  const int c0 = w * 16 + el, c1 = c0 + 8;
+  const int c0 = w * 24 + el;
   const int lstep = tid >> 4, lq = tid & 15;
-  v2f S[2][3];
-#pragma unroll
-  for (int c = 0; c < 2; ++c)
+  v2f S[3][3];
+#pragma unroll
+  for (int c = 0; c < 3; ++c)
 #pragma unroll
     for (int j = 0; j < 3; ++j) S[c][j] = v2f{0.f, 0.f};
   float hst = 0.f;
@@ -910,7 +999,7 @@
     rla = *(const uint2*)(RLA + (size_t)row * 256 + hd * 64 + lq * 4);
     rbx = *(const uint2*)(RBX + (size_t)row * 256 + hd * 64 + lq * 4);
   };
-  auto commit = [&](int c) {
+  auto commit = [&](int c, int) {
     float* d = buf + (size_t)((c & 1) * TC + lstep) * GST;
     const float qs = 0.14433756729740643f;
     if (lq < 12) {
@@ -937,55 +1026,68 @@
     *(uint4*)rd = ro;
   };
   issue(0);
-  commit(0);
+  commit(0, 0);
   __syncthreads();
   constexpr int NCH = NSTEP / TC;
 #pragma unroll 1
   for (int c = 0; c < NCH; ++c) {
-    if (c + 1 < NCH) issue(c + 1);
+    const int cn = (c + 1 < NCH) ? c + 1 : c;
+    issue(cn);
     const float* cb = buf + (size_t)(c & 1) * TC * GST;
     float* ob = obuf + (c & 1) * TC * 96;
-    if (w < 6) {
+    if (w < 4) {
+      auto ld = [&](int s) {
+        GlOps o;
+        const float* sb = cb + s * GST + dg * 8;
+        o.a03 = *(const float4*)(sb);
+        o.a45 = *(const float2*)(sb + 4);
+        o.k03 = *(const float4*)(sb + 64);
+        o.k45 = *(const float2*)(sb + 68);
+        o.q03 = *(const float4*)(sb + 128);
+        o.q45 = *(const float2*)(sb + 132);
+        const float* vb = cb + s * GST + 192 + c0;
+        o.v0 = vb[0]; o.v1 = vb[8]; o.v2 = vb[16];
+        return o;
+      };
+      GlOps cur = ld(0);
 #pragma unroll 4
       for (int s = 0; s < TC; ++s) {
-        const float* sb = cb + s * GST + dg * 8;
-        float4 a03 = *(const float4*)(sb);
-        float2 a45 = *(const float2*)(sb + 4);
-        float4 k03 = *(const float4*)(sb + 64);
-        float2 k45 = *(const float2*)(sb + 68);
-        float4 q03 = *(const float4*)(sb + 128);
-        float2 q45 = *(const float2*)(sb + 132);
-        float v0 = cb[s * GST + 192 + c0], v1 = cb[s * GST + 192 + c1];
-        v2f al[3] = {v2f{a03.x, a03.y}, v2f{a03.z, a03.w}, v2f{a45.x, a45.y}};
-        v2f kk[3] = {v2f{k03.x, k03.y}, v2f{k03.z, k03.w}, v2f{k45.x, k45.y}};
-        v2f qq[3] = {v2f{q03.x, q03.y}, v2f{q03.z, q03.w}, v2f{q45.x, q45.y}};
-        v2f vv0 = {v0, v0}, vv1 = {v1, v1};
-#pragma unroll
-        for (int j = 0; j < 3; ++j) {
-          S[0][j] = pkfma(al[j], S[0][j], kk[j] * vv0);
-          S[1][j] = pkfma(al[j], S[1][j], kk[j] * vv1);
-        }
-        v2f o0 = qq[0] * S[0][0], o1 = qq[0] * S[1][0];
-        o0 = pkfma(qq[1], S[0][1], o0); o1 = pkfma(qq[1], S[1][1], o1);
-        o0 = pkfma(qq[2], S[0][2], o0); o1 = pkfma(qq[2], S[1][2], o1);
-        float r0 = oct_sum(o0.x + o0.y), r1 = oct_sum(o1.x + o1.y);
-        if (dg == 0) {
-          ob[s * 96 + c0] = r0;
-          ob[s * 96 + c1] = r1;
-        }
-      }
-    } else if (w == 6) {
+        GlOps nxt = ld((s + 1) & (TC - 1));
+        v2f al[3] = {v2f{cur.a03.x, cur.a03.y}, v2f{cur.a03.z, cur.a03.w}, v2f{cur.a45.x, cur.a45.y}};
+        v2f kk[3] = {v2f{cur.k03.x, cur.k03.y}, v2f{cur.k03.z, cur.k03.w}, v2f{cur.k45.x, cur.k45.y}};
+        v2f qq[3] = {v2f{cur.q03.x, cur.q03.y}, v2f{cur.q03.z, cur.q03.w}, v2f{cur.q45.x, cur.q45.y}};
+        v2f vv[3] = {v2f{cur.v0, cur.v0}, v2f{cur.v1, cur.v1}, v2f{cur.v2, cur.v2}};
+        float r[3];
+#pragma unroll
+        for (int ci = 0; ci < 3; ++ci) {
+#pragma unroll
+          for (int j = 0; j < 3; ++j) S[ci][j] = pkfma(al[j], S[ci][j], kk[j] * vv[ci]);
+          v2f o = qq[0] * S[ci][0];
+          o = pkfma(qq[1], S[ci][1], o);
+          o = pkfma(qq[2], S[ci][2], o);
+          r[ci] = o.x + o.y;
+        }
+        r[0] += dpp_f<0xB1>(r[0]); r[1] += dpp_f<0xB1>(r[1]); r[2] += dpp_f<0xB1>(r[2]);
+        r[0] += dpp_f<0x4E>(r[0]); r[1] += dpp_f<0x4E>(r[1]); r[2] += dpp_f<0x4E>(r[2]);
+        r[0] += dpp_f<0x141>(r[0]); r[1] += dpp_f<0x141>(r[1]); r[2] += dpp_f<0x141>(r[2]);
+        float* op = ob + s * 96 + c0;
+        op[0] = r[0]; op[8] = r[1]; op[16] = r[2];
+        cur = nxt;
+      }
+    } else if (w == 4) {
       const unsigned* rb = rgbuf + (size_t)(c & 1) * TC * 64 + lane;
       u16* hb = hbuf + (size_t)(c & 1) * TC * 64 + lane;
-#pragma unroll 8
+      unsigned uu[TC];
+#pragma unroll
+      for (int s = 0; s < TC; ++s) uu[s] = rb[s * 64];
+#pragma unroll
       for (int s = 0; s < TC; ++s) {
-        unsigned u = rb[s * 64];
-        float a = __expf(lo2f(u));
-        hst = fmaf(a, hst, hi2f(u));
+        float a = __expf(lo2f(uu[s]));
+        hst = fmaf(a, hst, hi2f(uu[s]));
         hb[s * 64] = f2bf(hst);
       }
     }
-    if (c + 1 < NCH) commit(c + 1);
+    commit(c + 1, cn);
     __syncthreads();
     {
       int row = seq_row(b, dir, c * TC + lstep);
@@ -1006,11 +1108,11 @@
   __syncthreads();
 }
 
-DEV void phase_scan(PTag p, int l) {
+DEV void phase_scan(PTag p, int l, int mode) {
   const int lbid = my_bid();
   for (int task = lbid; task < 256; task += gridDim.x) {
-    if (task < 192) scan_rwkv(p, l, task);
-    else scan_gla_rg(p, l, task - 192);
+    if (task < 192) { if (mode != 2) scan_rwkv(p, l, task); }
+    else { if (mode != 1) scan_gla_rg(p, l, task - 192); }
   }
 }
 
@@ -1021,7 +1123,6 @@
 DEV void phase_post(PTag p, int l) {
   const int ltid = my_tid();
   const int lbid = my_bid();
-  (void)ltid; (void)lbid;
   const int lane = ltid & 63;
   const int gw = lbid * 8 + (ltid >> 6), nw = gridDim.x * 8;
   char* ar = KWS + OFF_AR;
@@ -1036,11 +1137,38 @@
   const float* k_a = KP(rw_k_a) + (size_t)l * 384;
   const float* ln_w = KP(rw_ln_w) + (size_t)l * 384;
   const float* ln_b = KP(rw_ln_b) + (size_t)l * 384;
+  float gn0 = gnorm[lane], gn1 = (lane < 32) ? gnorm[64 + lane] : 0.f;
+  float rkc[6], kac[6], lwc[6], lbc[6];
+#pragma unroll
+  for (int j = 0; j < 6; ++j) {
+    rkc[j] = r_k[j * 64 + lane]; kac[j] = k_a[j * 64 + lane];
+    lwc[j] = ln_w[j * 64 + lane]; lbc[j] = ln_b[j * 64 + lane];
+  }
+  const int l32 = lane < 32 ? lane : 0;
   for (int row = gw; row < NT; row += nw) {
+    uint2 hf = *(const uint2*)(RGH + (size_t)row * 256 + lane * 4);
+    uint2 hb = *(const uint2*)(RGH + (size_t)NT * 256 + (size_t)row * 256 + lane * 4);
+    uint2 gb = *(const uint2*)(Z1 + (size_t)row * Z1W + 256 + lane * 4);
+    const u16* of = RWY + (size_t)2 * NT * 384 + (size_t)row * 384;
+    const u16* ob = RWY + (size_t)3 * NT * 384 + (size_t)row * 384;
+    const u16* og = Z1 + (size_t)row * Z1W + 1280;
+    u16 gof0[4], gob0[4], gog0[4], gof1[4], gob1[4], gog1[4];
+#pragma unroll
+    for (int hd = 0; hd < 4; ++hd) {
+      gof0[hd] = of[hd * 96 + lane]; gob0[hd] = ob[hd * 96 + lane]; gog0[hd] = og[hd * 96 + lane];
+      gof1[hd] = of[hd * 96 + 64 + l32]; gob1[hd] = ob[hd * 96 + 64 + l32]; gog1[hd] = og[hd * 96 + 64 + l32];
+    }
+    size_t ro = (size_t)row * 384;
+    u16 wyf[6], wyb[6], wr[6], wk[6], wv[6], waf[6], wab[6], wg[6];
+#pragma unroll
+    for (int j = 0; j < 6; ++j) {
+      int idx = j * 64 + lane;
+      wyf[j] = RWY[ro + idx]; wyb[j] = RWY[(size_t)NT * 384 + ro + idx];
+      wr[j] = RWP[ro + idx]; wk[j] = RWP[(size_t)NT * 384 + ro + idx]; wv[j] = RWP[(size_t)2 * NT * 384 + ro + idx];
+      waf[j] = RWP[(size_t)5 * NT * 384 + ro + idx]; wab[j] = RWP[(size_t)6 * NT * 384 + ro + idx];
+      wg[j] = Gg[ro + idx];
+    }
     {
-      uint2 hf = *(const uint2*)(RGH + (size_t)row * 256 + lane * 4);
-      uint2 hb = *(const uint2*)(RGH + (size_t)NT * 256 + (size_t)row * 256 + lane * 4);
-      uint2 gb = *(const uint2*)(Z1 + (size_t)row * Z1W + 256 + lane * 4);
       float y0 = (lo2f(hf.x) + lo2f(hb.x)) * gelu_tanh(lo2f(gb.x));
       float y1 = (hi2f(hf.x) + hi2f(hb.x)) * gelu_tanh(hi2f(gb.x));
       float y2 = (lo2f(hf.y) + lo2f(hb.y)) * gelu_tanh(lo2f(gb.y));
@@ -1049,52 +1177,36 @@
       o.x = pack2(y0, y1); o.y = pack2(y2, y3);
       *(uint2*)(YM + (size_t)row * 1024 + lane * 4) = o;
     }
-    {
-      const u16* of = RWY + (size_t)2 * NT * 384 + (size_t)row * 384;
-      const u16* ob = RWY + (size_t)3 * NT * 384 + (size_t)row * 384;
-      const u16* og = Z1 + (size_t)row * Z1W + 1280;
-#pragma unroll
-      for (int hd = 0; hd < 4; ++hd) {
-        float v0 = bf2f(of[hd * 96 + lane]) + bf2f(ob[hd * 96 + lane]);
-        float v1 = 0.f;
-        if (lane < 32) v1 = bf2f(of[hd * 96 + 64 + lane]) + bf2f(ob[hd * 96 + 64 + lane]);
-        float ss = wave_sum(v0 * v0 + v1 * v1);
-        float rs = rsqrtf(ss * (1.f / 96.f) + 1e-6f);
-        float g0 = bf2f(og[hd * 96 + lane]);
-        YM[(size_t)row * 1024 + 256 + hd * 96 + lane] = f2bf(v0 * rs * gnorm[lane] * siluf_(g0));
-        if (lane < 32) {
-          float g1 = bf2f(og[hd * 96 + 64 + lane]);
-          YM[(size_t)row * 1024 + 256 + hd * 96 + 64 + lane] = f2bf(v1 * rs * gnorm[64 + lane] * siluf_(g1));
-        }
-      }
-    }
-    {
-      size_t ro = (size_t)row * 384;
-#pragma unroll
-      for (int j = 0; j < 6; ++j) {
-        int idx = j * 64 + lane;
-        float y = bf2f(RWY[ro + idx]) + bf2f(RWY[(size_t)NT * 384 + ro + idx]);
-        float mean = wave_sum(y) * (1.f / 64.f);
-        float dlt = y - mean;
-        float var = wave_sum(dlt * dlt) * (1.f / 64.f);
-        float yn = dlt * rsqrtf(var + 64e-5f) * ln_w[idx] + ln_b[idx];
-        float r = bf2f(RWP[ro + idx]);
-        float k = bf2f(RWP[(size_t)NT * 384 + ro + idx]);
-        float v = bf2f(RWP[(size_t)2 * NT * 384 + ro + idx]);
-        float af = bf2f(RWP[(size_t)5 * NT * 384 + ro + idx]);
-        float ab = bf2f(RWP[(size_t)6 * NT * 384 + ro + idx]);
-        float bon = wave_sum(r * k * r_k[idx] * (2.f + (af + ab - 2.f) * k_a[idx]));
-        yn += bon * v;
-        float g = bf2f(Gg[ro + idx]);
-        YM[(size_t)row * 1024 + 640 + idx] = f2bf(yn * g);
-      }
+#pragma unroll
+    for (int hd = 0; hd < 4; ++hd) {
+      float v0 = bf2f(gof0[hd]) + bf2f(gob0[hd]);
+      float v1 = (lane < 32) ? (bf2f(gof1[hd]) + bf2f(gob1[hd])) : 0.f;
+      float ss = wave_sum(v0 * v0 + v1 * v1);
+      float rs = rsqrtf(ss * (1.f / 96.f) + 1e-6f);
+      YM[(size_t)row * 1024 + 256 + hd * 96 + lane] = f2bf(v0 * rs * gn0 * siluf_(bf2f(gog0[hd])));
+      if (lane < 32)
+        YM[(size_t)row * 1024 + 256 + hd * 96 + 64 + lane] = f2bf(v1 * rs * gn1 * siluf_(bf2f(gog1[hd])));
+    }
+#pragma unroll
+    for (int j = 0; j < 6; ++j) {
+      int idx = j * 64 + lane;
+      float y = bf2f(wyf[j]) + bf2f(wyb[j]);
+      float r = bf2f(wr[j]), k = bf2f(wk[j]), v = bf2f(wv[j]);
+      float af = bf2f(waf[j]), ab = bf2f(wab[j]);
+      float mean = wave_sum(y) * (1.f / 64.f);
+      float dlt = y - mean;
+      float var = wave_sum(dlt * dlt) * (1.f / 64.f);
+      float bon = wave_sum(r * k * rkc[j] * (2.f + (af + ab - 2.f) * kac[j]));
+      float yn = dlt * rsqrtf(var + 64e-5f) * lwc[j] + lbc[j];
+      yn += bon * v;
+      YM[(size_t)row * 1024 + 640 + idx] = f2bf(yn * bf2f(wg[j]));
     }
   }
 }
 
 constexpr int NPHASES = 2 + 12 * 4;
 
-DEV void run_phase(PTag p, int ph) {
+DEV void run_phase(PTag p, int ph, int rep) {
   float* mod = (float*)(KWS + OFF_MOD);
   char* ws = KWS;
   u16* XN = (u16*)(ws + OFF_XN);
@@ -1134,7 +1246,7 @@
       phase_prep(p, l);
       break;
     case 5:
-      phase_scan(p, l);
+      phase_scan(p, l, rep == 0 ? 0 : SCAN_PROBE_MODE);
       break;
     case 6:
       phase_post(p, l);
@@ -1195,7 +1307,7 @@
     const int reps = phase_reps(ph);
     for (int r = 0; r < reps; ++r) {
       if (ph > ph_lo || r > 0) grid.sync();
-      run_phase(p, ph);
+      run_phase(p, ph, r);
     }
   }
 }
```
